# Performance work log

Hardware: AMD Instinct MI355X
Metric: run time of the kernel (lower is better)

Reference implementation:

```python
"""Hybrid decoder trunk: DEPTH layers, each = RMSNorm -> four parallel causal token mixers
(short gated conv, chunked causal spatial-gating MLP, multi-scale trailing-pool mixer,
forgetting attention) fed from ONE combined input projection, each branch lifted to D_MODEL,
merged by per-channel sigmoid gates, ONE output projection, residual add; then
RMSNorm -> PEER product-key single-neuron expert FFN, residual add. Final RMSNorm.
Input x: (BATCH, SEQ, D_MODEL) float32. Output: (BATCH, SEQ, D_MODEL).
"""
import jax, jax.numpy as jnp
from jax import lax

D_MODEL = 2048
BATCH = 1
SEQ = 8192
DEPTH = 4

HEAD_DIM = 128
GROUPS = 4
BRANCH_W = GROUPS * HEAD_DIM
N_BRANCH = 4
CONV_W = 3
CHUNK = 128
POOL_WINDOWS = (2, 4, 8, 16)
Q_BLOCK = 128
PEER_HEADS = 8
PEER_KEYS = 128
PEER_N = PEER_KEYS * PEER_KEYS
PEER_DKEY = 256
PEER_HALF = PEER_DKEY // 2
PEER_TOPK = 16
TOKEN_BLOCK = 128
EPS = 1e-6

OFF_A = 0
OFF_B = OFF_A + 3 * BRANCH_W
OFF_C = OFF_B + 2 * BRANCH_W
OFF_D = OFF_C + BRANCH_W
OFF_G = OFF_D + 3 * BRANCH_W + GROUPS


def rmsnorm(x, g):
    xf = x.astype(jnp.float32)
    y = xf * lax.rsqrt(jnp.mean(xf * xf, axis=-1, keepdims=True) + EPS)
    return (y * g.astype(jnp.float32)).astype(x.dtype)


def short_conv_mixer(cols, conv_w):
    b, c, h = jnp.split(cols, 3, axis=-1)
    z = c * h
    kern = conv_w[:, None, :].astype(z.dtype)
    y = lax.conv_general_dilated(z, kern, window_strides=(1,), padding=((CONV_W - 1, 0),),
                                 dimension_numbers=('NWC', 'WIO', 'NWC'),
                                 feature_group_count=BRANCH_W)
    return b * y


def sgu_mixer(cols, norm_g, w_s, bias):
    zc = jax.nn.gelu(cols)
    u, v = jnp.split(zc, 2, axis=-1)
    v = rmsnorm(v, norm_g)
    bsz, s, _ = v.shape
    v = v.reshape(bsz, s // CHUNK, CHUNK, GROUPS, HEAD_DIM)
    mask = jnp.tril(jnp.ones((CHUNK, CHUNK), dtype=bool))
    w = jnp.where(mask[None], w_s, 0).astype(v.dtype)
    sv = jnp.einsum('gts,bcsgd->bctgd', w, v) + bias.T[:, :, None].astype(v.dtype)
    return u * sv.reshape(bsz, s, BRANCH_W)


def pool_mixer(p, pool_w, scale):
    bsz, s, _ = p.shape
    pf = p.astype(jnp.float32)
    cs = jnp.concatenate([jnp.zeros((bsz, 1, BRANCH_W), jnp.float32), jnp.cumsum(pf, axis=1)], axis=1)
    t = jnp.arange(1, s + 1, dtype=jnp.float32)
    outs = []
    for g, w in enumerate(POOL_WINDOWS):
        sl = slice(g * HEAD_DIM, (g + 1) * HEAD_DIM)
        csg = cs[..., sl]
        lag = jnp.concatenate([jnp.zeros((bsz, w - 1, HEAD_DIM), jnp.float32), csg[:, :s - w + 1]], axis=1)
        mean = (csg[:, 1:] - lag) / jnp.minimum(t, float(w))[None, :, None]
        outs.append(mean - pf[..., sl])
    pooled = jnp.stack(outs, axis=2).astype(p.dtype)
    y = jnp.einsum('bsgi,gio->bsgo', pooled, pool_w)
    return y.reshape(bsz, s, BRANCH_W) * scale


def forgetting_attention(cols, forget_b):
    bsz, s, _ = cols.shape
    q = cols[..., 0:BRANCH_W].reshape(bsz, s, GROUPS, HEAD_DIM)
    k = cols[..., BRANCH_W:2 * BRANCH_W].reshape(bsz, s, GROUPS, HEAD_DIM)
    v = cols[..., 2 * BRANCH_W:3 * BRANCH_W].reshape(bsz, s, GROUPS, HEAD_DIM)
    f_logit = cols[..., 3 * BRANCH_W:].astype(jnp.float32) + forget_b.astype(jnp.float32)
    F = jnp.cumsum(jax.nn.log_sigmoid(f_logit), axis=1)
    Fk = jnp.transpose(F, (0, 2, 1))
    nblk = s // Q_BLOCK
    qb = q.reshape(bsz, nblk, Q_BLOCK, GROUPS, HEAD_DIM).transpose(1, 0, 2, 3, 4)
    Fb = F.reshape(bsz, nblk, Q_BLOCK, GROUPS).transpose(1, 0, 3, 2)
    key_pos = jnp.arange(s)
    scale = HEAD_DIM ** -0.5

    def block(args):
        q_i, F_i, i = args
        qpos = i * Q_BLOCK + jnp.arange(Q_BLOCK)
        sc = jnp.einsum('bqhd,bkhd->bhqk', q_i, k).astype(jnp.float32) * scale
        sc = sc + F_i[..., None] - Fk[:, :, None, :]
        sc = jnp.where((qpos[:, None] >= key_pos[None, :])[None, None], sc, -jnp.inf)
        pr = jax.nn.softmax(sc, axis=-1).astype(v.dtype)
        return jnp.einsum('bhqk,bkhd->bqhd', pr, v)

    o = lax.map(block, (qb, Fb, jnp.arange(nblk)))
    return o.transpose(1, 0, 2, 3, 4).reshape(bsz, s, BRANCH_W)


def peer_ffn(h, wq, keys, u_tab, v_tab):
    bsz, s, d = h.shape
    q = (h @ wq).reshape(bsz, s, PEER_HEADS, 2, PEER_HALF)
    sc = jnp.einsum('bshpc,hpnc->bshpn', q, keys).astype(jnp.float32)
    vals, idx = lax.top_k(sc, PEER_TOPK)
    cand = vals[..., 0, :, None] + vals[..., 1, None, :]
    cand_idx = idx[..., 0, :, None] * PEER_KEYS + idx[..., 1, None, :]
    kk = PEER_TOPK * PEER_TOPK
    top_vals, top_pos = lax.top_k(cand.reshape(bsz, s, PEER_HEADS, kk), PEER_TOPK)
    expert = jnp.take_along_axis(cand_idx.reshape(bsz, s, PEER_HEADS, kk), top_pos, axis=-1)
    gate = jax.nn.softmax(top_vals, axis=-1).astype(h.dtype)
    nblk = (bsz * s) // TOKEN_BLOCK
    hb = h.reshape(nblk, TOKEN_BLOCK, d)
    eb = expert.reshape(nblk, TOKEN_BLOCK, PEER_HEADS, PEER_TOPK)
    gb = gate.reshape(nblk, TOKEN_BLOCK, PEER_HEADS, PEER_TOPK)

    def block(args):
        h_i, e_i, g_i = args
        u = u_tab[e_i]
        a = g_i * jax.nn.gelu(jnp.einsum('td,thkd->thk', h_i, u))
        return jnp.einsum('thk,thkd->td', a, v_tab[e_i])

    out = lax.map(block, (hb, eb, gb))
    return out.reshape(bsz, s, d)


def setup_inputs(seed: int = 0) -> dict:
    key = jax.random.key(seed)
    ks = jax.random.split(key, 24)
    f32 = jnp.float32
    nrm = lambda k, shape, sc: jax.random.normal(k, shape, f32) * sc
    D = D_MODEL
    x = nrm(ks[0], (BATCH, SEQ, D), 1.0)
    norm1_g = 1.0 + nrm(ks[1], (DEPTH, D), 0.05)
    w_mix = nrm(ks[2], (DEPTH, D, OFF_D + 3 * BRANCH_W), D ** -0.5)
    w_fg = nrm(ks[3], (DEPTH, D, GROUPS), 0.1 * D ** -0.5)
    w_gate = nrm(ks[4], (DEPTH, D, N_BRANCH * D), D ** -0.5)
    w_in = jnp.concatenate([w_mix, w_fg, w_gate], axis=-1)
    conv_w = nrm(ks[5], (DEPTH, CONV_W, BRANCH_W), CONV_W ** -0.5)
    sgu_norm_g = 1.0 + nrm(ks[6], (DEPTH, BRANCH_W), 0.05)
    sgu_w = nrm(ks[7], (DEPTH, GROUPS, CHUNK, CHUNK), CHUNK ** -0.5)
    sgu_b = 1.0 + nrm(ks[8], (DEPTH, GROUPS, CHUNK), 0.1)
    pool_w = nrm(ks[9], (DEPTH, GROUPS, HEAD_DIM, HEAD_DIM), HEAD_DIM ** -0.5)
    pool_scale = 1.0 + nrm(ks[10], (DEPTH, BRANCH_W), 0.1)
    forget_b = 2.0 + nrm(ks[11], (DEPTH, GROUPS), 0.5)
    w_branch = nrm(ks[12], (DEPTH, N_BRANCH, BRANCH_W, D), BRANCH_W ** -0.5)
    w_out = nrm(ks[13], (DEPTH, D, D), D ** -0.5)
    norm2_g = 1.0 + nrm(ks[14], (DEPTH, D), 0.05)
    peer_wq = nrm(ks[15], (DEPTH, D, PEER_HEADS * PEER_DKEY), D ** -0.5)
    peer_keys = nrm(ks[16], (DEPTH, PEER_HEADS, 2, PEER_KEYS, PEER_HALF), PEER_HALF ** -0.5)
    peer_u = nrm(ks[17], (DEPTH, PEER_N, D), D ** -0.5)
    peer_v = nrm(ks[18], (DEPTH, PEER_N, D), (PEER_HEADS * PEER_TOPK) ** -0.5)
    final_g = 1.0 + nrm(ks[19], (D,), 0.05)
    return {"x": x, "norm1_g": norm1_g, "w_in": w_in, "conv_w": conv_w,
            "sgu_norm_g": sgu_norm_g, "sgu_w": sgu_w, "sgu_b": sgu_b,
            "pool_w": pool_w, "pool_scale": pool_scale, "forget_b": forget_b,
            "w_branch": w_branch, "w_out": w_out, "norm2_g": norm2_g,
            "peer_wq": peer_wq, "peer_keys": peer_keys, "peer_u": peer_u,
            "peer_v": peer_v, "final_g": final_g}


def reference(x, norm1_g, w_in, conv_w, sgu_norm_g, sgu_w, sgu_b, pool_w, pool_scale,
              forget_b, w_branch, w_out, norm2_g, peer_wq, peer_keys, peer_u, peer_v, final_g):
    bsz, s, d = x.shape
    h = x
    for l in range(DEPTH):
        xn = rmsnorm(h, norm1_g[l])
        z = xn @ w_in[l]
        oa = short_conv_mixer(z[..., OFF_A:OFF_B], conv_w[l])
        ob = sgu_mixer(z[..., OFF_B:OFF_C], sgu_norm_g[l], sgu_w[l], sgu_b[l])
        oc = pool_mixer(z[..., OFF_C:OFF_D], pool_w[l], pool_scale[l])
        od = forgetting_attention(z[..., OFF_D:OFF_G], forget_b[l])
        branches = jnp.stack([oa, ob, oc, od], axis=2)
        gates = jax.nn.sigmoid(z[..., OFF_G:].reshape(bsz, s, N_BRANCH, d))
        y = jnp.einsum('bsnm,nmd->bsnd', branches, w_branch[l])
        merged = jnp.einsum('bsnd,bsnd->bsd', gates, y)
        h = h + merged @ w_out[l]
        h = h + peer_ffn(rmsnorm(h, norm2_g[l]), peer_wq[l], peer_keys[l], peer_u[l], peer_v[l])
    return rmsnorm(h, final_g)
```

## Files before the change

kernel.hip:

```cpp
#include <hip/hip_runtime.h>
#include <cstdio>
#include <cstdint>

#define LAS __attribute__((address_space(3)))
#define GAS __attribute__((address_space(1)))
typedef unsigned short bf16_t;
typedef short bf16x8 __attribute__((ext_vector_type(8)));
typedef short s16x4 __attribute__((ext_vector_type(4)));
typedef float f32x2 __attribute__((ext_vector_type(2)));
typedef float f32x4 __attribute__((ext_vector_type(4)));
typedef float f32x16 __attribute__((ext_vector_type(16)));
typedef unsigned u32x2 __attribute__((ext_vector_type(2)));
typedef unsigned u32x4 __attribute__((ext_vector_type(4)));
typedef long i64x2 __attribute__((ext_vector_type(2)));

#ifndef N_LAUNCH_MODE
#define N_LAUNCH_MODE 1
#endif

constexpr int SEQ = 8192, DM = 2048, DEPTH = 4, BWID = 512;
constexpr int NMIX = 4608, NGATE = 8192, NIN = 12800, INCOLS = 12804;
constexpr int PEER_N = 16384;
constexpr float A_SCALE = 64.f;
constexpr float V_SCALE = 16.f;
constexpr float U_SCALE = 64.f;
constexpr int C_A = 0, C_B = 1536, C_C = 2560, C_Q = 3072, C_K = 3584, C_V = 4096;
constexpr float EPS = 1e-6f;
constexpr int NTHREADS = 512, NWAVES = 8;

constexpr size_t al256(size_t x) { return (x + 255) & ~(size_t)255; }
constexpr size_t WS_CTL = 0, CTL_BYTES = 1u << 20;
constexpr size_t WS_WIN = WS_CTL + CTL_BYTES;
constexpr size_t WS_WB = WS_WIN + (size_t)DEPTH * NIN * DM * 2;
constexpr size_t WS_WO = WS_WB + (size_t)DEPTH * 4 * DM * BWID * 2;
constexpr size_t WS_WQ = WS_WO + (size_t)DEPTH * DM * DM * 2;
constexpr size_t WS_KEYS = WS_WQ + (size_t)DEPTH * DM * DM * 2;
constexpr size_t WS_U = WS_KEYS + (size_t)DEPTH * 8 * 2 * 128 * 128 * 2;
constexpr size_t WS_V = WS_U + (size_t)DEPTH * PEER_N * DM * 2;
constexpr size_t WS_SGUW = WS_V + (size_t)DEPTH * PEER_N * DM * 2;
constexpr size_t WS_POOLW = WS_SGUW + (size_t)DEPTH * 4 * 128 * 128 * 2;
constexpr size_t WS_WFG = WS_POOLW + (size_t)DEPTH * 4 * 128 * 128 * 2;
constexpr size_t WS_H = WS_WFG + (size_t)DEPTH * 4 * DM * 4;
constexpr size_t WS_MACC = WS_H + (size_t)SEQ * DM * 4;
constexpr size_t WS_XN = WS_MACC + (size_t)SEQ * DM * 4;
constexpr size_t WS_ZMIX = WS_XN + (size_t)SEQ * DM * 2;
constexpr size_t WS_ZGATE = WS_ZMIX + (size_t)SEQ * NMIX * 2;
constexpr size_t WS_BR = WS_ZGATE + (size_t)SEQ * NGATE * 2;
constexpr size_t WS_MERGED = WS_BR + (size_t)SEQ * DM * 2;
constexpr size_t WS_Q = WS_MERGED + (size_t)SEQ * DM * 2;
constexpr size_t WS_FLOG = WS_Q + (size_t)SEQ * DM * 2;
constexpr size_t WS_F = WS_FLOG + (size_t)SEQ * 4 * 4;
constexpr size_t WS_PIDX = WS_F + (size_t)SEQ * 4 * 4;
constexpr size_t WS_PGATE = WS_PIDX + (size_t)SEQ * 128 * 4;
constexpr size_t WS_PQ = WS_PGATE + (size_t)SEQ * 128 * 4;
constexpr size_t WS_AB = WS_PQ + (size_t)8 * SEQ * 128 * 4;
constexpr size_t WS_HN8 = WS_AB + (size_t)SEQ * 128 * 2;
constexpr size_t WS_SSQP = WS_HN8 + (size_t)SEQ * DM;
constexpr size_t WS_RS2 = WS_SSQP + (size_t)SEQ * 32 * 4;
constexpr size_t WS_END = WS_RS2 + (size_t)SEQ * 4;
static_assert(WS_WB % 256 == 0 && WS_U % 256 == 0 && WS_H % 256 == 0 && WS_ZMIX % 256 == 0 && WS_F % 256 == 0, "ws alignment");

constexpr int LDS_BYTES = 155648;
constexpr int LDS_BARW = LDS_BYTES - 64;

struct Params {
    const float *x, *norm1_g, *w_in, *conv_w, *sgu_norm_g, *sgu_w, *sgu_b, *pool_w, *pool_scale, *forget_b, *w_branch, *w_out, *norm2_g, *peer_wq, *peer_keys, *peer_u, *peer_v, *final_g;
    float* out;
    bf16_t *WinT, *WbT, *WoT, *WqT, *keysB, *uS, *vS, *sguW, *poolWT;
    float *wfg, *h, *macc, *flog, *F, *pgate, *pq;
    bf16_t* aB;
    unsigned char *uS8, *vS8, *hn8, *aB8;
    float *ssqp, *rs2;
    bf16_t *xn, *zmix, *br, *merged, *q;
    bf16_t* po;
    unsigned char* zgate;
    int* pidx;
    unsigned* ctl;
};
struct Args { const float* in[18]; float* out; unsigned char* ws; int ph_lo, ph_hi; };
constexpr int TPW = 16;
constexpr int LDS_PTAB = LDS_BYTES - 256;
constexpr int LDS_RSTAB = 135168;
constexpr int LDS_MISC = LDS_BYTES - 512;
constexpr int CW_MIXQ = 8192;
constexpr int CW_KN = 12288;
constexpr int CW_QCNT = 16384;

__device__ __forceinline__ unsigned f2bf(float f) { unsigned u = __float_as_uint(f); return (u + 0x7fffu + ((u >> 16) & 1u)) >> 16; }
__device__ __forceinline__ unsigned pk2(float lo, float hi) { return f2bf(lo) | (f2bf(hi) << 16); }
__device__ __forceinline__ float bflo(unsigned w) { return __uint_as_float(w << 16); }
__device__ __forceinline__ float bfhi(unsigned w) { return __uint_as_float(w & 0xffff0000u); }
__device__ __forceinline__ float bf1(bf16_t v) { return __uint_as_float((unsigned)v << 16); }
__device__ __forceinline__ unsigned cvtpk(float lo, float hi) { unsigned r; asm volatile("v_cvt_pk_bf16_f32 %0, %1, %2" : "=v"(r) : "v"(lo), "v"(hi)); return r; }
__device__ __forceinline__ float clamp8(float x) { return fminf(fmaxf(x, -448.f), 448.f); }
__device__ __forceinline__ float gelu_t(float x) {
    const float u = x + 0.044715f * x * x * x;
    const float e = __builtin_amdgcn_exp2f(-2.3022081985f * u);
    return x * __builtin_amdgcn_rcpf(1.0f + e);
}
__device__ __forceinline__ float sigmoid_f(float x) { return __builtin_amdgcn_rcpf(1.0f + __builtin_amdgcn_exp2f(-1.4426950409f * x)); }
__device__ __forceinline__ float wave_sum(float v) {
#pragma unroll
    for (int o = 1; o < 64; o <<= 1) v += __shfl_xor(v, o);
    return v;
}
__device__ __forceinline__ unsigned xb_xcc_id() { return (unsigned)__builtin_amdgcn_s_getreg((3 << 11) | 20) & 0xFu; }
__device__ __forceinline__ int ltid() { int t = threadIdx.x; asm volatile("" : "+v"(t)); return t; }
__device__ __forceinline__ int lbid() { int b = blockIdx.x; asm volatile("" : "+s"(b)); return b; }
__device__ __forceinline__ f32x4 mfma16(bf16x8 x, bf16x8 y, f32x4 c) { return __builtin_amdgcn_mfma_f32_16x16x32_bf16(x, y, c, 0, 0, 0); }

namespace pg8 {
constexpr int BM = 256, BK = 64, HALF = 128, HTB = HALF * BK * 2, STAGE_BYTES = 8 * HTB, NXCD = 8, WGM = 8;
__host__ __device__ __forceinline__ int lds_byte(int r, int c) { const int st = (r >> 4) * 2 + (c >> 5), rr = r & 15, cc = c & 31, ob = rr * 64 + cc * 2; return st * 1024 + (ob ^ (((ob >> 9) & 1) << 5)); }
__host__ __device__ __forceinline__ void stage_rc(int b, int& R, int& C) { const int st = b / 1024, sb = b % 1024, swz = sb ^ (((sb >> 9) & 1) << 5); R = (st >> 1) * 16 + swz / 64; C = (st & 1) * 32 + (swz % 64) / 2; }
__host__ __device__ __forceinline__ int perm32(int rho) { const int n = rho >> 4, i = rho & 15; return 8 * (i >> 2) + 4 * n + (i & 3); }

struct Unit { int pm, pn, aco, bro; };
struct Gemm { const bf16_t* A; const bf16_t* Bt; int M, N, K, lda, ldb; };

struct StaticOrder {
    int nM, nN, nwg, G, c, i0, imax;
    __host__ __device__ __forceinline__ void init(int M, int N, int G_, int c_) { nM = M / BM; nN = N / BM; nwg = nM * nN; G = G_; c = c_; i0 = 0; imax = 1 << 30; }
    __host__ __device__ __forceinline__ bool next(int i_, Unit& u) const {
        const int i = i_ + i0; if (i >= imax) return false;
        const long L = (long)i * G + c; if (L >= nwg) return false;
        int wgid = (int)L; { const int q = nwg / NXCD, r = nwg % NXCD, xcd = wgid % NXCD, off = wgid / NXCD; wgid = (xcd < r ? xcd * (q + 1) : r * (q + 1) + (xcd - r) * q) + off; }
        const int nig = WGM * nN, gid = wgid / nig, fm = gid * WGM, gsz = (nM - fm) < WGM ? (nM - fm) : WGM;
        u.pm = fm + ((wgid % nig) % gsz); u.pn = (wgid % nig) / gsz; u.aco = 0; u.bro = 0; return true;
    }
};
struct MergeOrder {
    StaticOrder so;
    __host__ __device__ __forceinline__ bool next(int i, Unit& u) const { if (!so.next(i >> 2, u)) return false; const int n = i & 3; u.aco = n * BWID; u.bro = n * DM; return true; }
};

template <class Epi, class Sched>
__device__ __forceinline__ void gemm_phase(LAS unsigned char* lds, const Gemm g, const Sched& S, const Epi& E) {
    const int tid = ltid(), wid = __builtin_amdgcn_readfirstlane(tid >> 6), lane = tid & 63, wr = wid >> 2, wc = wid & 3, fr = lane & 15, fq = lane >> 4;
    const int K = g.K, nt = K / BK;
    unsigned voffA[2], voffB[2];
#pragma unroll
    for (int i = 0; i < 2; ++i) { int R, C; stage_rc(tid * 16 + i * 8192, R, C); const int Rb = Epi::PERM ? ((R & ~31) + perm32(R & 31)) : R;
        voffA[i] = (unsigned)(R * g.lda + C) * 2u; voffB[i] = (unsigned)(Rb * g.ldb + C) * 2u; }
    const size_t kstep = (size_t)(BK * 2);
    const size_t hstepA = (size_t)HALF * g.lda * 2, hstepB = (size_t)HALF * g.ldb * 2;
    const unsigned ldsw = (unsigned)wid * 1024u;
    const int aoff = lds_byte(wr * 64 + fr, fq * 8), boff = lds_byte(wc * 32 + fr, fq * 8);
#define PG8_UA(u) ((const char*)g.A + ((size_t)(u).pm * BM * g.lda + (size_t)(u).aco) * 2)
#define PG8_UB(u) ((const char*)g.Bt + ((size_t)((u).pn * BM + (u).bro) * g.ldb) * 2)
#define PG8_SA(b, h) (((b) * 2 + (h)) * HTB)
#define PG8_SB(b, h) ((4 + (b) * 2 + (h)) * HTB)
#define PG8_STAGE(bufoff, gbase, voff) do { _Pragma("unroll") for (int _i = 0; _i < 2; ++_i) \
        __builtin_amdgcn_global_load_lds((const unsigned*)((const char*)(gbase) + (voff)[_i]), (LAS unsigned*)(lds + (bufoff) + ldsw + _i * 8192), 16, 0, 0); } while (0)
#define PG8_LDA(dst, b, h) do { _Pragma("unroll") for (int m = 0; m < 4; ++m) _Pragma("unroll") for (int k = 0; k < 2; ++k) dst[m][k] = *(const LAS bf16x8*)(lds + PG8_SA(b, h) + aoff + m * 2048 + k * 1024); } while (0)
#define PG8_LDB(dst, b, h) do { _Pragma("unroll") for (int n = 0; n < 2; ++n) _Pragma("unroll") for (int k = 0; k < 2; ++k) dst[n][k] = *(const LAS bf16x8*)(lds + PG8_SB(b, h) + boff + n * 2048 + k * 1024); } while (0)
#define PG8_MMA(ai, bj, At, Bt) do { __builtin_amdgcn_s_setprio(1); _Pragma("unroll") for (int m = 0; m < 4; ++m) _Pragma("unroll") for (int n = 0; n < 2; ++n) _Pragma("unroll") for (int k = 0; k < 2; ++k) \
        acc[ai][bj][m][n] = __builtin_amdgcn_mfma_f32_16x16x32_bf16(Bt[n][k], At[m][k], acc[ai][bj][m][n], 0, 0, 0); __builtin_amdgcn_s_setprio(0); } while (0)
#define PG8_WAIT_V(n) asm volatile("s_waitcnt vmcnt(" #n ")" ::: "memory")
#define PG8_WAIT_L(n) asm volatile("s_waitcnt lgkmcnt(" #n ")" ::: "memory")
#define PG8_BAR __builtin_amdgcn_s_barrier()
#define PG8_SCHED __builtin_amdgcn_sched_barrier(0)
    Unit cur, nxt; int ui = 0;
    if (!S.next(0, cur)) return;
    f32x4 acc[2][2][4][2];
#pragma unroll
    for (int a = 0; a < 2; ++a)
#pragma unroll
        for (int b = 0; b < 2; ++b)
#pragma unroll
            for (int m = 0; m < 4; ++m)
#pragma unroll
                for (int n = 0; n < 2; ++n) acc[a][b][m][n] = (f32x4){0.f, 0.f, 0.f, 0.f};
    bf16x8 At[4][2], B0[2][2], B1[2][2];
    const char* cA = PG8_UA(cur); const char* cB = PG8_UB(cur);
    PG8_STAGE(PG8_SB(0, 0), cB, voffB); PG8_STAGE(PG8_SB(0, 1), cB + hstepB, voffB); PG8_STAGE(PG8_SA(0, 0), cA, voffA); PG8_STAGE(PG8_SA(0, 1), cA + hstepA, voffA);
    if (wr == 1) PG8_BAR;
    PG8_WAIT_V(2); PG8_BAR;
    PG8_STAGE(PG8_SB(1, 0), cB + kstep, voffB); PG8_STAGE(PG8_SA(1, 0), cA + kstep, voffA); PG8_STAGE(PG8_SB(1, 1), cB + hstepB + kstep, voffB);
    PG8_WAIT_V(6); PG8_BAR;
    for (;;) {
        const bool has_next = S.next(ui + 1, nxt);
        const char* nA = has_next ? PG8_UA(nxt) : cA; const char* nB = has_next ? PG8_UB(nxt) : cB;
        for (int t = 0; t < nt; t += 2) {
            const bool last = (t == nt - 2);
            const char* a1 = cA + (size_t)(t + 1) * kstep;
            const char* a2 = last ? nA : cA + (size_t)(t + 2) * kstep; const char* b2 = last ? nB : cB + (size_t)(t + 2) * kstep;
            const char* a3 = a2 + kstep; const char* b3 = b2 + kstep;
            PG8_LDB(B0, 0, 0); PG8_LDB(B1, 0, 1); PG8_SCHED; PG8_LDA(At, 0, 0); PG8_STAGE(PG8_SA(1, 1), a1 + hstepA, voffA);
            PG8_WAIT_V(8); PG8_WAIT_L(0); PG8_BAR; PG8_MMA(0, 0, At, B0); PG8_MMA(0, 1, At, B1); PG8_BAR; PG8_SCHED;
            PG8_LDA(At, 0, 1); PG8_STAGE(PG8_SB(0, 0), b2, voffB); PG8_STAGE(PG8_SB(0, 1), b2 + hstepB, voffB); PG8_STAGE(PG8_SA(0, 0), a2, voffA);
            PG8_WAIT_V(8); PG8_WAIT_L(0); PG8_BAR; PG8_MMA(1, 0, At, B0); PG8_MMA(1, 1, At, B1); PG8_BAR; PG8_SCHED;
            PG8_LDB(B0, 1, 0); PG8_LDB(B1, 1, 1); PG8_SCHED; PG8_LDA(At, 1, 0); PG8_STAGE(PG8_SA(0, 1), a2 + hstepA, voffA);
            PG8_WAIT_V(8); PG8_WAIT_L(0); PG8_BAR; PG8_MMA(0, 0, At, B0); PG8_MMA(0, 1, At, B1); PG8_BAR; PG8_SCHED;
            PG8_LDA(At, 1, 1); PG8_STAGE(PG8_SB(1, 0), b3, voffB); PG8_STAGE(PG8_SB(1, 1), b3 + hstepB, voffB); PG8_STAGE(PG8_SA(1, 0), a3, voffA);
            PG8_WAIT_V(8); PG8_WAIT_L(0); PG8_BAR; PG8_MMA(1, 0, At, B0); PG8_MMA(1, 1, At, B1); PG8_BAR; PG8_SCHED;
        }
        if (wr == 0) PG8_BAR;
        bool keep = false;
        if constexpr (Epi::HORNER) keep = E.scale(acc, cur, wr, wc, fr, fq); else E(acc, cur, wr, wc, fr, fq);
        if (!has_next) break;
        if (!keep) {
#pragma unroll
        for (int a = 0; a < 2; ++a)
#pragma unroll
            for (int b = 0; b < 2; ++b)
#pragma unroll
                for (int m = 0; m < 4; ++m)
#pragma unroll
                    for (int n = 0; n < 2; ++n) acc[a][b][m][n] = (f32x4){0.f, 0.f, 0.f, 0.f};
        }
        cur = nxt; cA = nA; cB = nB; ++ui;
        if (wr == 1) PG8_BAR;
    }
    PG8_WAIT_V(0);
    PG8_BAR;
#undef PG8_UA
#undef PG8_UB
#undef PG8_SA
#undef PG8_SB
#undef PG8_STAGE
#undef PG8_LDA
#undef PG8_LDB
#undef PG8_MMA
#undef PG8_WAIT_V
#undef PG8_WAIT_L
#undef PG8_BAR
#undef PG8_SCHED
}

__device__ __forceinline__ size_t gate_off(int row, int gcol) { return ((size_t)(row >> 4) * (NGATE / 32) + (size_t)(gcol >> 5)) * 512 + (size_t)((row & 15) * 32 + (gcol & 31)); }
struct EpiInproj {
    static constexpr bool PERM = true; static constexpr bool HORNER = false;
    bf16_t* zmix; unsigned char* zgate; unsigned* kn;
    __device__ __forceinline__ void operator()(const f32x4 (&acc)[2][2][4][2], const Unit& u, int wr, int wc, int fr, int fq) const {
        if (u.pn == C_K / BM || u.pn == C_K / BM + 1) {
#pragma unroll
            for (int bj = 0; bj < 2; ++bj) { float mx = 0.f;
#pragma unroll
                for (int ai = 0; ai < 2; ++ai)
#pragma unroll
                    for (int m = 0; m < 4; ++m) { const f32x4 a = acc[ai][bj][m][0], b = acc[ai][bj][m][1];
                        float q2 = (a[0] * a[0] + a[1] * a[1]) + (a[2] * a[2] + a[3] * a[3]) + (b[0] * b[0] + b[1] * b[1]) + (b[2] * b[2] + b[3] * b[3]);
                        q2 += __shfl_xor(q2, 16); q2 += __shfl_xor(q2, 32); mx = fmaxf(mx, q2); }
#pragma unroll
                for (int o = 1; o < 16; o <<= 1) mx = fmaxf(mx, __shfl_xor(mx, o));
                if ((threadIdx.x & 63) == 0) atomicMax(kn + ((u.pn - C_K / BM) * 2 + bj) * 4 + wc, __float_as_uint(mx)); }
        }
        const int row0 = u.pm * BM + wr * 64 + fr; int colt = u.pn * BM; const bool gate = colt >= NMIX;
        if (gate) {
            const int col0 = colt - NMIX + wc * 32 + 8 * fq;
#pragma unroll
            for (int ai = 0; ai < 2; ++ai)
#pragma unroll
                for (int m = 0; m < 4; ++m) { const int grow = row0 + ai * HALF + m * 16;
#pragma unroll
                    for (int bj = 0; bj < 2; ++bj) { const f32x4 v0 = acc[ai][bj][m][0], v1 = acc[ai][bj][m][1]; unsigned w0 = 0u, w1 = 0u;
#pragma unroll
                        for (int e = 0; e < 4; ++e) { w0 = __builtin_amdgcn_cvt_pk_u8_f32(__builtin_truncf(sigmoid_f(v0[e]) * 255.f + 0.5f), e, w0);
                                                      w1 = __builtin_amdgcn_cvt_pk_u8_f32(__builtin_truncf(sigmoid_f(v1[e]) * 255.f + 0.5f), e, w1); }
                        *(u32x2*)(zgate + gate_off(grow, col0 + bj * HALF)) = (u32x2){w0, w1}; } }
            return;
        }
        bf16_t* base = zmix; const int ldc = NMIX;
        const int col0 = colt + wc * 32 + 8 * fq;
#pragma unroll
        for (int ai = 0; ai < 2; ++ai)
#pragma unroll
            for (int m = 0; m < 4; ++m) { bf16_t* rowp = base + (size_t)(row0 + ai * HALF + m * 16) * ldc + col0;
#pragma unroll
                for (int bj = 0; bj < 2; ++bj) { const f32x4 v0 = acc[ai][bj][m][0], v1 = acc[ai][bj][m][1];
                    u32x4 w; w.x = cvtpk(v0[0], v0[1]); w.y = cvtpk(v0[2], v0[3]); w.z = cvtpk(v1[0], v1[1]); w.w = cvtpk(v1[2], v1[3]);
                    *(u32x4*)(rowp + bj * HALF) = w; } }
    }
};
struct EpiBf16 {
    static constexpr bool PERM = true; static constexpr bool HORNER = false;
    bf16_t* O; int ldc;
    __device__ __forceinline__ void operator()(const f32x4 (&acc)[2][2][4][2], const Unit& u, int wr, int wc, int fr, int fq) const {
        const int row0 = u.pm * BM + wr * 64 + fr; const int col0 = u.pn * BM + wc * 32 + 8 * fq;
#pragma unroll
        for (int ai = 0; ai < 2; ++ai)
#pragma unroll
            for (int m = 0; m < 4; ++m) { bf16_t* rowp = O + (size_t)(row0 + ai * HALF + m * 16) * ldc + col0;
#pragma unroll
                for (int bj = 0; bj < 2; ++bj) { const f32x4 v0 = acc[ai][bj][m][0], v1 = acc[ai][bj][m][1];
                    u32x4 w; w.x = cvtpk(v0[0], v0[1]); w.y = cvtpk(v0[2], v0[3]); w.z = cvtpk(v1[0], v1[1]); w.w = cvtpk(v1[2], v1[3]);
                    *(u32x4*)(rowp + bj * HALF) = w; } }
    }
};
struct EpiMerge {
    static constexpr bool PERM = true; static constexpr bool HORNER = true;
    const unsigned char* G; bf16_t* merged;
    __device__ __forceinline__ bool scale(f32x4 (&acc)[2][2][4][2], const Unit& u, int wr, int wc, int fr, int fq) const {
        const int n = u.aco >> 9; const int col0 = u.pn * BM + wc * 32 + 8 * fq; const bool last = (n == 3);
#pragma unroll
        for (int ai = 0; ai < 2; ++ai) {
            u32x2 gw[4][2], gx[4][2];
#pragma unroll
            for (int m = 0; m < 4; ++m) { const int r = u.pm * BM + ai * HALF + wr * 64 + m * 16 + fr;
#pragma unroll
                for (int bj = 0; bj < 2; ++bj) { const int c = col0 + bj * HALF;
                    gw[m][bj] = *(const u32x2*)(G + gate_off(r, n * DM + c));
                    gx[m][bj] = last ? gw[m][bj] : *(const u32x2*)(G + gate_off(r, (n + 1) * DM + c)); } }
#pragma unroll
            for (int m = 0; m < 4; ++m) { const int r = u.pm * BM + ai * HALF + wr * 64 + m * 16 + fr;
#pragma unroll
                for (int bj = 0; bj < 2; ++bj) { const int c = col0 + bj * HALF; const u32x2 g = gw[m][bj], x = gx[m][bj];
                    f32x4 v0 = acc[ai][bj][m][0], v1 = acc[ai][bj][m][1];
#pragma unroll
                    for (int e = 0; e < 4; ++e) {
                        const float k0 = fmaxf((float)((g.x >> (8 * e)) & 0xffu), 1.f), k1 = fmaxf((float)((g.y >> (8 * e)) & 0xffu), 1.f);
                        const float d0 = last ? (1.f / 255.f) : __builtin_amdgcn_rcpf(fmaxf((float)((x.x >> (8 * e)) & 0xffu), 1.f));
                        const float d1 = last ? (1.f / 255.f) : __builtin_amdgcn_rcpf(fmaxf((float)((x.y >> (8 * e)) & 0xffu), 1.f));
                        v0[e] *= k0 * d0; v1[e] *= k1 * d1; }
                    if (last) { u32x4 w; w.x = cvtpk(v0[0], v0[1]); w.y = cvtpk(v0[2], v0[3]); w.z = cvtpk(v1[0], v1[1]); w.w = cvtpk(v1[2], v1[3]);
                        *(u32x4*)(merged + (size_t)r * DM + c) = w; }
                    else { acc[ai][bj][m][0] = v0; acc[ai][bj][m][1] = v1; } } }
        }
        return !last;
    }
};
struct EpiResNorm {
    static constexpr bool PERM = true; static constexpr bool HORNER = false;
    const float* base; const bf16_t* po; float* h; const float* gain; bf16_t* xn; unsigned char* hn8; float* part;
    __device__ __forceinline__ void operator()(const f32x4 (&acc)[2][2][4][2], const Unit& u, int wr, int wc, int fr, int fq) const {
        const int col0 = u.pn * BM + wc * 32 + 8 * fq;
        f32x4 gv[2][2];
#pragma unroll
        for (int bj = 0; bj < 2; ++bj) { gv[bj][0] = *(const f32x4*)(gain + col0 + bj * HALF); gv[bj][1] = *(const f32x4*)(gain + col0 + bj * HALF + 4); }
#pragma unroll
        for (int ai = 0; ai < 2; ++ai)
#pragma unroll
            for (int mp2 = 0; mp2 < 2; ++mp2) {
                f32x4 bv[2][2][2]; u32x4 pv[2][2];
#pragma unroll
                for (int mm = 0; mm < 2; ++mm) { const int r = u.pm * BM + ai * HALF + wr * 64 + (mp2 * 2 + mm) * 16 + fr;
#pragma unroll
                    for (int bj = 0; bj < 2; ++bj) { const f32x4* bp = (const f32x4*)(base + (size_t)r * DM + col0 + bj * HALF); bv[mm][bj][0] = bp[0]; bv[mm][bj][1] = bp[1];
                        pv[mm][bj] = (u32x4){0u, 0u, 0u, 0u}; if (po) pv[mm][bj] = *(const u32x4*)(po + (size_t)r * DM + col0 + bj * HALF); } }
#pragma unroll
                for (int mm = 0; mm < 2; ++mm) { const int m = mp2 * 2 + mm; const int r = u.pm * BM + ai * HALF + wr * 64 + m * 16 + fr; float q2 = 0.f;
#pragma unroll
                    for (int bj = 0; bj < 2; ++bj) { const size_t off = (size_t)r * DM + col0 + bj * HALF; const u32x4 pw_ = pv[mm][bj];
                        const f32x4 v0 = bv[mm][bj][0] + acc[ai][bj][m][0] + (f32x4){bflo(pw_.x), bfhi(pw_.x), bflo(pw_.y), bfhi(pw_.y)}, v1 = bv[mm][bj][1] + acc[ai][bj][m][1] + (f32x4){bflo(pw_.z), bfhi(pw_.z), bflo(pw_.w), bfhi(pw_.w)};
                        f32x4* hp = (f32x4*)(h + off); hp[0] = v0; hp[1] = v1;
                        q2 += (v0[0] * v0[0] + v0[1] * v0[1]) + (v0[2] * v0[2] + v0[3] * v0[3]) + (v1[0] * v1[0] + v1[1] * v1[1]) + (v1[2] * v1[2] + v1[3] * v1[3]);
                        const f32x4 y0 = v0 * gv[bj][0], y1 = v1 * gv[bj][1];
                        u32x4 w; w.x = cvtpk(y0[0], y0[1]); w.y = cvtpk(y0[2], y0[3]); w.z = cvtpk(y1[0], y1[1]); w.w = cvtpk(y1[2], y1[3]);
                        *(u32x4*)(xn + off) = w;
                        int f0 = __builtin_amdgcn_cvt_pk_fp8_f32(clamp8(y0[0]), clamp8(y0[1]), 0, false); f0 = __builtin_amdgcn_cvt_pk_fp8_f32(clamp8(y0[2]), clamp8(y0[3]), f0, true);
                        int f1 = __builtin_amdgcn_cvt_pk_fp8_f32(clamp8(y1[0]), clamp8(y1[1]), 0, false); f1 = __builtin_amdgcn_cvt_pk_fp8_f32(clamp8(y1[2]), clamp8(y1[3]), f1, true);
                        *(u32x2*)(hn8 + off) = (u32x2){(unsigned)f0, (unsigned)f1}; }
                    q2 += __shfl_xor(q2, 16); q2 += __shfl_xor(q2, 32);
                    if (fq == 0) part[(size_t)r * 32 + u.pn * 4 + wc] = q2; }
            }
    }
};
__device__ __forceinline__ float row_rs(const float* part, int r) {
    const f32x4* pp = (const f32x4*)(part + (size_t)r * 32); float s = 0.f;
#pragma unroll
    for (int k = 0; k < 8; ++k) { const f32x4 v = pp[k]; s += v[0]; s += v[1]; s += v[2]; s += v[3]; }
    return __builtin_amdgcn_rsqf(s * (1.f / DM) + EPS);
}
struct EpiScaleBf16 {
    static constexpr bool PERM = true; static constexpr bool HORNER = false;
    bf16_t* O; int ldc; const float* part; const LAS float* rstab; int tab_pm;
    __device__ __forceinline__ void operator()(const f32x4 (&acc)[2][2][4][2], const Unit& u, int wr, int wc, int fr, int fq) const {
        const int row0 = u.pm * BM + wr * 64 + fr; const int col0 = u.pn * BM + wc * 32 + 8 * fq;
#pragma unroll
        for (int ai = 0; ai < 2; ++ai)
#pragma unroll
            for (int m = 0; m < 4; ++m) { const int r = row0 + ai * HALF + m * 16; bf16_t* rowp = O + (size_t)r * ldc + col0;
                const float rs = (u.pm == tab_pm) ? rstab[r - u.pm * BM] : row_rs(part, r);
#pragma unroll
                for (int bj = 0; bj < 2; ++bj) { const f32x4 v0 = acc[ai][bj][m][0] * rs, v1 = acc[ai][bj][m][1] * rs;
                    u32x4 w; w.x = cvtpk(v0[0], v0[1]); w.y = cvtpk(v0[2], v0[3]); w.z = cvtpk(v1[0], v1[1]); w.w = cvtpk(v1[2], v1[3]);
                    *(u32x4*)(rowp + bj * HALF) = w; } }
    }
};
}

namespace fa {
constexpr float SCALE = 0.08838834764831845f, INV_SCALE = 11.313708498984761f, THR = 8.f;
constexpr int QBLK = 32, KVBLK = 64, QB = 256;
constexpr int SHM_V = KVBLK * 128 * 2, SHM_K = KVBLK * 128 * 2;
constexpr int OFF_V = 0, OFF_K = 2 * SHM_V, OFF_FK = OFF_K + 2 * SHM_K, OFF_WS = OFF_FK + 2 * 64 * 4;
#define KSWZ(row, colB) ((row) * 256 + ((colB) ^ (((row) & 7) << 4)))
#define SBAR() __builtin_amdgcn_sched_barrier(0)
__device__ __forceinline__ int v_st(int k, int c) { const int kk = (k & ~0xC) | ((k & 4) << 1) | ((k & 8) >> 1); return ((kk >> 3) * 4 + (c >> 5)) * 512 + ((kk & 7) * 32 + (c & 31)) * 2; }
__device__ __forceinline__ int v_rd_base(int lane) { return ((lane & 3) << 3) | (((lane >> 2) & 3) << 6) | (((lane >> 4) & 1) << 5) | (((lane >> 5) & 1) << 8); }
constexpr int v_rd_off(int d0, int ks, int half) { return d0 * 512 + ks * 4096 + half * 2048; }
__device__ __forceinline__ int crow(int r, int hi) { return (r & 3) + 8 * (r >> 2) + 4 * hi; }
__device__ __forceinline__ void mask_tile(f32x16& p0, f32x16& p1, int dq) {
    const float NEG = -__builtin_inff();
#pragma unroll
    for (int r = 0; r < 16; ++r) {
        const int c = (r & 3) + 8 * (r >> 2);
        if (dq - c < 0) p0[r] = NEG;
        if (dq - c - 32 < 0) p1[r] = NEG;
    }
}
__device__ __forceinline__ void partialSM(f32x16& p0, f32x16& p1, float& m_reg, float& mn, float& alpha) {
    float pmax = p0[0];
#pragma unroll
    for (int r = 1; r < 16; ++r) pmax = fmaxf(pmax, p0[r]);
#pragma unroll
    for (int r = 0; r < 16; ++r) pmax = fmaxf(pmax, p1[r]);
    { auto rr = __builtin_amdgcn_permlane32_swap(__float_as_uint(pmax), __float_as_uint(pmax), false, false);
      pmax = fmaxf(__uint_as_float(rr[0]), __uint_as_float(rr[1])); }
    constexpr float C2 = 1.4426950408889634f * SCALE;
    if (__builtin_expect(__all((pmax - m_reg) * SCALE <= THR), 1)) { mn = m_reg; alpha = 1.f; }
    else { mn = fmaxf(m_reg, pmax); alpha = __builtin_amdgcn_exp2f((m_reg - mn) * C2); m_reg = mn; }
    const float mnL = -mn * C2;
#pragma unroll
    for (int r = 0; r < 16; ++r) p0[r] = fmaf(p0[r], C2, mnL);
#pragma unroll
    for (int r = 0; r < 16; ++r) p1[r] = fmaf(p1[r], C2, mnL);
#pragma unroll
    for (int r = 0; r < 16; ++r) p0[r] = __builtin_amdgcn_exp2f(p0[r]);
}
__device__ __forceinline__ void finishSM(f32x16& p0, f32x16& p1, float alpha, float& l_reg, bf16x8& pa0, bf16x8& pa1, bf16x8& pa2, bf16x8& pa3) {
#pragma unroll
    for (int r = 0; r < 16; ++r) p1[r] = __builtin_amdgcn_exp2f(p1[r]);
    float ps = 0;
#pragma unroll
    for (int r = 0; r < 16; ++r) ps += p0[r];
#pragma unroll
    for (int r = 0; r < 16; ++r) ps += p1[r];
    { auto rr = __builtin_amdgcn_permlane32_swap(__float_as_uint(ps), __float_as_uint(ps), false, false);
      ps = __uint_as_float(rr[0]) + __uint_as_float(rr[1]); }
    l_reg = l_reg * alpha + ps;
#define PK4(P, B_, OUT) do { unsigned a0 = cvtpk(P[B_+0], P[B_+1]), a1 = cvtpk(P[B_+2], P[B_+3]);                          \
        unsigned b0 = cvtpk(P[B_+4], P[B_+5]), b1 = cvtpk(P[B_+6], P[B_+7]);                                             \
        auto r0 = __builtin_amdgcn_permlane32_swap(a0, b0, false, false); auto r1 = __builtin_amdgcn_permlane32_swap(a1, b1, false, false); \
        u32x4 w = {r0[0], r1[0], r0[1], r1[1]}; OUT = *reinterpret_cast<bf16x8*>(&w); } while (0)
    PK4(p0, 0, pa0); PK4(p0, 8, pa1); PK4(p1, 0, pa2); PK4(p1, 8, pa3);
#undef PK4
}
__device__ __forceinline__ void qkt(f32x16& p0, f32x16& p1, const LAS char* kbuf, const LAS float* fk, float Fq, int r32, int hi, const bf16x8* qr) {
#pragma unroll
    for (int a = 0; a < 4; ++a) { const f32x4 f0 = *(const LAS f32x4*)(fk + 8 * a + 4 * hi), f1 = *(const LAS f32x4*)(fk + 32 + 8 * a + 4 * hi);
#pragma unroll
        for (int b = 0; b < 4; ++b) { p0[4 * a + b] = (Fq - f0[b]) * INV_SCALE; p1[4 * a + b] = (Fq - f1[b]) * INV_SCALE; } }
    const LAS char* kb[4];
#pragma unroll
    for (int dd = 0; dd < 4; ++dd) kb[dd] = kbuf + KSWZ(r32, (dd * 16 + hi * 8) * 2);
#pragma unroll
    for (int d0 = 0; d0 < 8; ++d0) { const LAS char* a = kb[d0 & 3] + (d0 >> 2) * 128;
        bf16x8 b0 = *reinterpret_cast<const LAS bf16x8*>(a);
        bf16x8 b1 = *reinterpret_cast<const LAS bf16x8*>(a + 32 * 256);
        p0 = __builtin_amdgcn_mfma_f32_32x32x16_bf16(b0, qr[d0], p0, 0, 0, 0);
        p1 = __builtin_amdgcn_mfma_f32_32x32x16_bf16(b1, qr[d0], p1, 0, 0, 0); }
}
__device__ __forceinline__ void pv_tile(f32x16* o, int vb0, bf16x8 pa0, bf16x8 pa1, bf16x8 pa2, bf16x8 pa3) {
#define TRRD(dst, off) asm volatile("ds_read_b64_tr_b16 %0, %1 offset:%2" : "=&v"(dst) : "v"(vb0), "i"(off) : "memory")
#define PV_D0(d0) do { s16x4 l0, l1, l2, l3, h0, h1, h2, h3; constexpr int b_ = v_rd_off(d0, 0, 0); \
        TRRD(l0, b_); TRRD(h0, b_ + 2048); TRRD(l1, b_ + 4096); TRRD(h1, b_ + 6144); TRRD(l2, b_ + 8192); TRRD(h2, b_ + 10240); TRRD(l3, b_ + 12288); TRRD(h3, b_ + 14336); \
        asm volatile("s_waitcnt lgkmcnt(0)" ::: "memory"); SBAR();   \
        o[d0] = __builtin_amdgcn_mfma_f32_32x32x16_bf16(pa0, (bf16x8){l0[0], l0[1], l0[2], l0[3], h0[0], h0[1], h0[2], h0[3]}, o[d0], 0, 0, 0);   \
        o[d0] = __builtin_amdgcn_mfma_f32_32x32x16_bf16(pa1, (bf16x8){l1[0], l1[1], l1[2], l1[3], h1[0], h1[1], h1[2], h1[3]}, o[d0], 0, 0, 0);   \
        o[d0] = __builtin_amdgcn_mfma_f32_32x32x16_bf16(pa2, (bf16x8){l2[0], l2[1], l2[2], l2[3], h2[0], h2[1], h2[2], h2[3]}, o[d0], 0, 0, 0);   \
        o[d0] = __builtin_amdgcn_mfma_f32_32x32x16_bf16(pa3, (bf16x8){l3[0], l3[1], l3[2], l3[3], h3[0], h3[1], h3[2], h3[3]}, o[d0], 0, 0, 0); } while (0)
    PV_D0(0); PV_D0(1); PV_D0(2); PV_D0(3);
#undef PV_D0
#undef TRRD
}
__device__ __forceinline__ void attn_unit(const bf16_t* __restrict__ zmix, const float* __restrict__ Fh, bf16_t* __restrict__ br, int g, int qb, float kn2, LAS char* lds) {
    const int tid = ltid(), wid = __builtin_amdgcn_readfirstlane(tid >> 6), lane = tid & 63, r32 = lane & 31, hi = lane >> 5;
    const bf16_t* Zq = zmix + C_Q + g * 128; const bf16_t* Zk = zmix + C_K + g * 128; const bf16_t* Zv = zmix + C_V + g * 128;
    const int P0 = qb * QB, j_hi = (P0 + QB) / KVBLK;
    const int qlo = P0 + wid * QBLK, qm = qlo + r32 - 4 * hi;
    LAS char* V_lds = lds + OFF_V; LAS char* K_lds = lds + OFF_K; LAS float* FK_lds = (LAS float*)(lds + OFF_FK);
    LAS float* wsf = (LAS float*)(lds + OFF_WS) + wid * 64; LAS float* li_l = wsf; LAS float* al_l = wsf + 32;
    bf16x8 qr[8];
#pragma unroll
    for (int d0 = 0; d0 < 8; ++d0) qr[d0] = *(const bf16x8*)(Zq + (size_t)(qlo + r32) * NMIX + d0 * 16 + hi * 8);
    const float Fq = Fh[qlo + r32];
    int j_lo; float qrow2;
    {
        float qs = 0.f;
#pragma unroll
        for (int d0 = 0; d0 < 8; ++d0)
#pragma unroll
            for (int e = 0; e < 8; ++e) { const float v = bf1((bf16_t)qr[d0][e]); qs = fmaf(v, v, qs); }
        { auto rr = __builtin_amdgcn_permlane32_swap(__float_as_uint(qs), __float_as_uint(qs), false, false); qs = __uint_as_float(rr[0]) + __uint_as_float(rr[1]); }
        qrow2 = qs;
#pragma unroll
        for (int o_ = 1; o_ < 32; o_ <<= 1) qs = fmaxf(qs, __shfl_xor(qs, o_));
        LAS float* red = (LAS float*)(lds + OFF_WS);
        __syncthreads();
        if (lane == 0) red[wid] = qs;
        __syncthreads();
        float qn2 = red[0];
#pragma unroll
        for (int w = 1; w < 8; ++w) qn2 = fmaxf(qn2, red[w]);
        const float B2 = 2.f * sqrtf(qn2 * kn2) * SCALE * 1.01f + 0.5f;
        const float thr = -18.f - B2 - Fh[P0];
        const int ndiag0 = P0 / KVBLK;
        int cntskip = 0;
        if (tid < 128) { const bool sk = (tid < ndiag0) && (-Fh[tid * KVBLK + KVBLK - 1] < thr); const unsigned long long bal = __ballot(sk); cntskip = __popcll(bal); }
        __syncthreads();
        if (tid == 0 || tid == 64) red[8 + (tid >> 6)] = (float)cntskip;
        __syncthreads();
        j_lo = (int)(red[8] + red[9]);
        __syncthreads();
    }
    float m_reg = -1e30f, l_reg = 0.f; f32x16 o[4];
#pragma unroll
    for (int d = 0; d < 4; ++d)
#pragma unroll
        for (int r = 0; r < 16; ++r) o[d][r] = 0.f;
    const int sr = tid >> 4, sc = (tid & 15) * 8, vst0 = v_st(sr, sc), vst1 = v_st(32 + sr, sc), kws = KSWZ(sr, sc * 2);
    const int vbase = (int)(uintptr_t)V_lds + v_rd_base(lane);
    bf16x8 st_k0, st_k1, st_v0, st_v1; float st_f = 0.f;
#define SLOAD(kb) do { st_k0 = *(const bf16x8*)(Zk + (size_t)((kb) + sr) * NMIX + sc); st_k1 = *(const bf16x8*)(Zk + (size_t)((kb) + 32 + sr) * NMIX + sc); \
                       st_v0 = *(const bf16x8*)(Zv + (size_t)((kb) + sr) * NMIX + sc); st_v1 = *(const bf16x8*)(Zv + (size_t)((kb) + 32 + sr) * NMIX + sc); \
                       if (tid < 64) st_f = Fh[(kb) + tid]; } while (0)
#define SWRITE(bf) do { *(LAS bf16x8*)(K_lds + (bf) * SHM_K + kws) = st_k0; *(LAS bf16x8*)(K_lds + (bf) * SHM_K + kws + 32 * 256) = st_k1; \
                        *(LAS bf16x8*)(V_lds + (bf) * SHM_V + vst0) = st_v0; *(LAS bf16x8*)(V_lds + (bf) * SHM_V + vst1) = st_v1; \
                        if (tid < 64) FK_lds[(bf) * 64 + tid] = st_f; } while (0)
    const float cbase = -(sqrtf(qrow2 * kn2) * SCALE * 1.01f + 0.25f) - Fq;
    LAS float* stopm = (LAS float*)(lds + OFF_WS + 2048);
    __syncthreads();
    int j = j_hi - 1;
    SLOAD(j * KVBLK); SWRITE(0);
    __syncthreads();
    f32x16 p0, p1; float mn, alpha; bf16x8 pa0, pa1, pa2, pa3;
    for (int t = 0;; ++t) {
        const int buf = t & 1, kb = j * KVBLK; const bool has_next = j > j_lo;
        if (has_next) SLOAD(kb - KVBLK);
        if (kb <= qlo + QBLK - 1) {
            qkt(p0, p1, K_lds + buf * SHM_K, FK_lds + buf * 64, Fq, r32, hi, qr);
            if (kb + KVBLK - 1 > qlo) mask_tile(p0, p1, qm - kb);
            partialSM(p0, p1, m_reg, mn, alpha);
            if (__any(alpha < 1.f)) { if (hi == 0) al_l[r32] = alpha; asm volatile("s_waitcnt lgkmcnt(0)" ::: "memory");
#pragma unroll
                for (int d_ = 0; d_ < 4; ++d_)
#pragma unroll
                    for (int r = 0; r < 16; ++r) o[d_][r] *= al_l[crow(r, hi)]; }
            finishSM(p0, p1, alpha, l_reg, pa0, pa1, pa2, pa3);
            pv_tile(o, vbase + buf * SHM_V, pa0, pa1, pa2, pa3);
        }
        float cm = fmaf(m_reg, SCALE, cbase);
#pragma unroll
        for (int o_ = 1; o_ < 32; o_ <<= 1) cm = fminf(cm, __shfl_xor(cm, o_));
        if (lane == 0) stopm[buf * 8 + wid] = cm;
        if (has_next) SWRITE(buf ^ 1);
        __syncthreads();
        if (!has_next) break;
        float cmin = stopm[buf * 8];
#pragma unroll
        for (int w = 1; w < 8; ++w) cmin = fminf(cmin, stopm[buf * 8 + w]);
        if (cmin >= 18.f - FK_lds[(buf ^ 1) * 64 + 63]) break;
        --j;
    }
#undef SLOAD
#undef SWRITE
    if (hi == 0) li_l[r32] = l_reg; asm volatile("s_waitcnt lgkmcnt(0)" ::: "memory");
    float rli[16];
#pragma unroll
    for (int r = 0; r < 16; ++r) rli[r] = __builtin_amdgcn_rcpf(li_l[crow(r, hi)]);
    bf16_t* Ow = br + (size_t)qlo * DM + 3 * BWID + g * 128;
#pragma unroll
    for (int r = 0; r < 16; ++r) { const int orow = crow(r, hi);
#pragma unroll
        for (int d0 = 0; d0 < 4; ++d0) { const float v = o[d0][r] * rli[r]; const float vn = __shfl_xor(v, 1);
            if ((r32 & 1) == 0) *(unsigned*)(Ow + (size_t)orow * DM + d0 * 32 + r32) = cvtpk(v, vn); } }
}
}

namespace mix {
constexpr int VR_STRIDE = 520;
constexpr int PL_STRIDE = 520;
__device__ __forceinline__ void unpk8(const u32x4 w, float (&f)[8]) { f[0] = bflo(w.x); f[1] = bfhi(w.x); f[2] = bflo(w.y); f[3] = bfhi(w.y); f[4] = bflo(w.z); f[5] = bfhi(w.z); f[6] = bflo(w.w); f[7] = bfhi(w.w); }
__device__ __forceinline__ void conv_item(const Params& p, int l, int t0) {
    const int tid = ltid(), cc = tid & 63, tg = tid >> 6, c = cc * 8, tf = t0 + tg * 16;
    const float* cw = p.conv_w + (size_t)l * 3 * BWID + c;
    float w[3][8];
#pragma unroll
    for (int j = 0; j < 3; ++j) { const f32x4 a = *(const f32x4*)(cw + j * BWID), b = *(const f32x4*)(cw + j * BWID + 4);
        w[j][0] = a[0]; w[j][1] = a[1]; w[j][2] = a[2]; w[j][3] = a[3]; w[j][4] = b[0]; w[j][5] = b[1]; w[j][6] = b[2]; w[j][7] = b[3]; }
    const bf16_t* zb = p.zmix + C_A + c; const bf16_t* zc = zb + BWID; const bf16_t* zh = zb + 2 * BWID;
    float z2[8], z1[8];
    { u32x4 c2 = {0u, 0u, 0u, 0u}, h2 = c2, c1 = c2, h1 = c2;
      if (tf >= 2) { c2 = *(const u32x4*)(zc + (size_t)(tf - 2) * NMIX); h2 = *(const u32x4*)(zh + (size_t)(tf - 2) * NMIX); }
      if (tf >= 1) { c1 = *(const u32x4*)(zc + (size_t)(tf - 1) * NMIX); h1 = *(const u32x4*)(zh + (size_t)(tf - 1) * NMIX); }
      float a[8], b[8]; unpk8(c2, a); unpk8(h2, b);
#pragma unroll
      for (int e = 0; e < 8; ++e) z2[e] = a[e] * b[e];
      unpk8(c1, a); unpk8(h1, b);
#pragma unroll
      for (int e = 0; e < 8; ++e) z1[e] = a[e] * b[e]; }
#pragma unroll 1
    for (int hb = 0; hb < 2; ++hb) {
        u32x4 cv[8], hv[8], bv[8];
#pragma unroll
        for (int i = 0; i < 8; ++i) { const size_t ro = (size_t)(tf + hb * 8 + i) * NMIX; cv[i] = *(const u32x4*)(zc + ro); hv[i] = *(const u32x4*)(zh + ro); bv[i] = *(const u32x4*)(zb + ro); }
#pragma unroll
        for (int i = 0; i < 8; ++i) { float a[8], b[8], g[8], y[8]; unpk8(cv[i], a); unpk8(hv[i], b); unpk8(bv[i], g);
#pragma unroll
            for (int e = 0; e < 8; ++e) { const float z0 = a[e] * b[e]; y[e] = g[e] * (w[0][e] * z2[e] + w[1][e] * z1[e] + w[2][e] * z0); z2[e] = z1[e]; z1[e] = z0; }
            u32x4 o; o.x = pk2(y[0], y[1]); o.y = pk2(y[2], y[3]); o.z = pk2(y[4], y[5]); o.w = pk2(y[6], y[7]);
            *(u32x4*)(p.br + (size_t)(tf + hb * 8 + i) * DM + c) = o; }
    }
}
__device__ __forceinline__ void sgu_item(const Params& p, int l, int t0, LAS unsigned char* lds) {
    const int tid = ltid(), wid = __builtin_amdgcn_readfirstlane(tid >> 6), lane = tid & 63, fr = lane & 15, fq = lane >> 4;
    LAS bf16_t* VR = (LAS bf16_t*)lds;
    __syncthreads();
    {
        const float* ngp = p.sgu_norm_g + (size_t)l * BWID + 8 * lane; const f32x4 n0 = *(const f32x4*)ngp, n1 = *(const f32x4*)(ngp + 4);
        const float ng[8] = {n0[0], n0[1], n0[2], n0[3], n1[0], n1[1], n1[2], n1[3]};
        u32x4 zr[16];
#pragma unroll
        for (int i = 0; i < 16; ++i) zr[i] = *(const u32x4*)(p.zmix + (size_t)(t0 + wid * 16 + i) * NMIX + C_B + BWID + 8 * lane);
#pragma unroll
        for (int i = 0; i < 16; ++i) { float v[8]; unpk8(zr[i], v); float ss = 0.f;
#pragma unroll
            for (int e = 0; e < 8; ++e) { v[e] = gelu_t(v[e]); ss += v[e] * v[e]; }
            const float rstd = __builtin_amdgcn_rsqf(wave_sum(ss) * (1.f / BWID) + EPS);
            u32x4 o; o.x = pk2(v[0] * rstd * ng[0], v[1] * rstd * ng[1]); o.y = pk2(v[2] * rstd * ng[2], v[3] * rstd * ng[3]);
            o.z = pk2(v[4] * rstd * ng[4], v[5] * rstd * ng[5]); o.w = pk2(v[6] * rstd * ng[6], v[7] * rstd * ng[7]);
            *(LAS u32x4*)(VR + (wid * 16 + i) * VR_STRIDE + 8 * lane) = o; }
    }
    __syncthreads();
    const int g = wid >> 1, dh = wid & 1;
    const int q4 = (lane & 15) >> 2, pl = lane & 3;
    const int vb0 = (int)(uintptr_t)VR + (fq * 8 + q4) * (VR_STRIDE * 2) + (g * 128 + dh * 64 + pl * 4) * 2, vb1 = vb0 + 64 * VR_STRIDE * 2;
    bf16x8 X[4][4];
#define TRX(dst, base, off) asm volatile("ds_read_b64_tr_b16 %0, %1 offset:%2" : "=&v"(dst) : "v"(base), "i"(off) : "memory")
#pragma unroll
    for (int xb = 0; xb < 4; ++xb)
#pragma unroll
        for (int ks = 0; ks < 4; ++ks) { s16x4 lo, hi; constexpr int RB = VR_STRIDE * 2;
            if (ks < 2) { TRX(lo, vb0, xb * 32 + (ks & 1) * 32 * RB); TRX(hi, vb0, xb * 32 + (ks & 1) * 32 * RB + 4 * RB); }
            else        { TRX(lo, vb1, xb * 32 + (ks & 1) * 32 * RB); TRX(hi, vb1, xb * 32 + (ks & 1) * 32 * RB + 4 * RB); }
            asm volatile("s_waitcnt lgkmcnt(0)" ::: "memory");
            X[xb][ks] = (bf16x8){lo[0], lo[1], lo[2], lo[3], hi[0], hi[1], hi[2], hi[3]}; }
#undef TRX
    const bf16_t* W = p.sguW + ((size_t)l * 4 + g) * 128 * 128;
    const float* bias = p.sgu_b + ((size_t)l * 4 + g) * 128;
#pragma unroll 1
    for (int tp = 0; tp < 4; ++tp) {
        bf16x8 Y[2][4]; u32x2 uw[2][4]; float bs[2];
#pragma unroll
        for (int h2 = 0; h2 < 2; ++h2) { const int t = (tp * 2 + h2) * 16 + fr; bs[h2] = bias[t];
#pragma unroll
            for (int ks = 0; ks < 4; ++ks) Y[h2][ks] = *(const bf16x8*)(W + (size_t)t * 128 + ks * 32 + fq * 8);
#pragma unroll
            for (int xb = 0; xb < 4; ++xb) uw[h2][xb] = *(const u32x2*)(p.zmix + (size_t)(t0 + t) * NMIX + C_B + g * 128 + dh * 64 + xb * 16 + 4 * fq); }
#pragma unroll
        for (int h2 = 0; h2 < 2; ++h2) { const int t = (tp * 2 + h2) * 16 + fr;
            f32x4 acc[4];
#pragma unroll
            for (int xb = 0; xb < 4; ++xb) acc[xb] = (f32x4){0.f, 0.f, 0.f, 0.f};
#pragma unroll
            for (int ks = 0; ks < 4; ++ks)
#pragma unroll
                for (int xb = 0; xb < 4; ++xb) acc[xb] = mfma16(X[xb][ks], Y[h2][ks], acc[xb]);
#pragma unroll
            for (int xb = 0; xb < 4; ++xb) { const int c = g * 128 + dh * 64 + xb * 16 + 4 * fq; const u32x2 u_ = uw[h2][xb];
                const float u0 = gelu_t(bflo(u_.x)), u1 = gelu_t(bfhi(u_.x)), u2 = gelu_t(bflo(u_.y)), u3 = gelu_t(bfhi(u_.y));
                u32x2 o; o.x = pk2(u0 * (acc[xb][0] + bs[h2]), u1 * (acc[xb][1] + bs[h2])); o.y = pk2(u2 * (acc[xb][2] + bs[h2]), u3 * (acc[xb][3] + bs[h2]));
                *(u32x2*)(p.br + (size_t)(t0 + t) * DM + BWID + c) = o; } }
    }
}
template <int W>
__device__ __forceinline__ void pool_fill(const bf16_t* zmix, LAS bf16_t* PL, int t0, int th, int lane) {
    constexpr int G = (W == 2) ? 0 : (W == 4) ? 1 : (W == 8) ? 2 : 3;
    const int ccl = lane & 15, ts = lane >> 4, c = G * 128 + ccl * 8;
#pragma unroll 1
    for (int hp = 0; hp < 2; ++hp) {
        const int tl0 = th * 64 + ts * 16 + hp * 8, ta0 = t0 + tl0;
        u32x4 R[8 + W - 1];
#pragma unroll
        for (int k = 0; k < 8 + W - 1; ++k) { const int ta = ta0 - (W - 1) + k; R[k] = (u32x4){0u, 0u, 0u, 0u}; if (ta >= 0) R[k] = *(const u32x4*)(zmix + (size_t)ta * NMIX + C_C + c); }
        float s[8];
#pragma unroll
        for (int e = 0; e < 8; ++e) s[e] = 0.f;
#pragma unroll
        for (int k = 0; k < W - 1; ++k) { float f[8]; unpk8(R[k], f);
#pragma unroll
            for (int e = 0; e < 8; ++e) s[e] += f[e]; }
#pragma unroll
        for (int i = 0; i < 8; ++i) { float f[8], d[8]; unpk8(R[W - 1 + i], f); unpk8(R[i], d);
            const int ta = ta0 + i; const float inv = 1.f / (float)((ta + 1 < W) ? ta + 1 : W);
            float o[8];
#pragma unroll
            for (int e = 0; e < 8; ++e) { s[e] += f[e]; o[e] = s[e] * inv - f[e]; s[e] -= d[e]; }
            u32x4 w; w.x = pk2(o[0], o[1]); w.y = pk2(o[2], o[3]); w.z = pk2(o[4], o[5]); w.w = pk2(o[6], o[7]);
            *(LAS u32x4*)(PL + (tl0 + i) * PL_STRIDE + c) = w; }
    }
}
__device__ __forceinline__ void pool_item(const Params& p, int l, int t0, LAS unsigned char* lds) {
    const int tid = ltid(), wid = __builtin_amdgcn_readfirstlane(tid >> 6), lane = tid & 63, fr = lane & 15, fq = lane >> 4;
    LAS bf16_t* PL = (LAS bf16_t*)lds;
    const int g = wid >> 1, oh = wid & 1;
    const bf16_t* WT = p.poolWT + ((size_t)l * 4 + g) * 128 * 128;
    __syncthreads();
    {
        const int gg = wid & 3, th = wid >> 2;
        if (gg == 0) pool_fill<2>(p.zmix, PL, t0, th, lane); else if (gg == 1) pool_fill<4>(p.zmix, PL, t0, th, lane);
        else if (gg == 2) pool_fill<8>(p.zmix, PL, t0, th, lane); else pool_fill<16>(p.zmix, PL, t0, th, lane);
    }
    bf16x8 X[4][4];
#pragma unroll
    for (int xb = 0; xb < 4; ++xb)
#pragma unroll
        for (int ks = 0; ks < 4; ++ks) X[xb][ks] = *(const bf16x8*)(WT + (size_t)(oh * 64 + xb * 16 + fr) * 128 + ks * 32 + fq * 8);
    __syncthreads();
    const float* sc = p.pool_scale + (size_t)l * BWID + g * 128;
    f32x4 sv[4];
#pragma unroll
    for (int xb = 0; xb < 4; ++xb) sv[xb] = *(const f32x4*)(sc + oh * 64 + xb * 16 + 4 * fq);
#pragma unroll 2
    for (int tb = 0; tb < 8; ++tb) {
        f32x4 acc[4];
#pragma unroll
        for (int xb = 0; xb < 4; ++xb) acc[xb] = (f32x4){0.f, 0.f, 0.f, 0.f};
#pragma unroll
        for (int ks = 0; ks < 4; ++ks) { const bf16x8 Y = *(const LAS bf16x8*)(PL + (tb * 16 + fr) * PL_STRIDE + g * 128 + ks * 32 + fq * 8);
#pragma unroll
            for (int xb = 0; xb < 4; ++xb) acc[xb] = mfma16(X[xb][ks], Y, acc[xb]); }
        const int t = tb * 16 + fr;
#pragma unroll
        for (int xb = 0; xb < 4; ++xb) { const int o0 = oh * 64 + xb * 16 + 4 * fq;
            u32x2 o; o.x = pk2(acc[xb][0] * sv[xb][0], acc[xb][1] * sv[xb][1]); o.y = pk2(acc[xb][2] * sv[xb][2], acc[xb][3] * sv[xb][3]);
            *(u32x2*)(p.br + (size_t)(t0 + t) * DM + 2 * BWID + g * 128 + o0) = o; }
    }
}
}

template <bool FORGET>
__device__ __forceinline__ void norm_phase(const Params& p, int l, const float* hsrc, const bf16_t* po, const float* gain, int gw, int ngw, int lane) {
    f32x4 gv[8], wf[4][8];
#pragma unroll
    for (int j = 0; j < 8; ++j) { gv[j] = ((const f32x4*)gain)[lane + 64 * j];
        if (FORGET) {
#pragma unroll
            for (int g = 0; g < 4; ++g) wf[g][j] = ((const f32x4*)(p.wfg + ((size_t)l * 4 + g) * DM))[lane + 64 * j]; } }
    for (int t = gw; t < SEQ; t += ngw) {
        const f32x4* hr = (const f32x4*)(hsrc + (size_t)t * DM) + lane;
        f32x4 v[8]; float ss = 0.f;
#pragma unroll
        for (int j = 0; j < 8; ++j) v[j] = hr[64 * j];
        if (po) {
#pragma unroll
            for (int j = 0; j < 8; ++j) { const u32x2 w = ((const u32x2*)(po + (size_t)t * DM))[lane + 64 * j]; v[j][0] += bflo(w.x); v[j][1] += bfhi(w.x); v[j][2] += bflo(w.y); v[j][3] += bfhi(w.y); } }
#pragma unroll
        for (int j = 0; j < 8; ++j) ss += (v[j][0] * v[j][0] + v[j][1] * v[j][1]) + (v[j][2] * v[j][2] + v[j][3] * v[j][3]);
        const float rstd = __builtin_amdgcn_rsqf(wave_sum(ss) * (1.f / DM) + EPS);
        float fd[4] = {0.f, 0.f, 0.f, 0.f};
        u32x2* o8 = (u32x2*)(p.xn + (size_t)t * DM) + lane;
#pragma unroll
        for (int j = 0; j < 8; ++j) { const f32x4 y = v[j] * rstd * gv[j];
            u32x2 w; w.x = pk2(y[0], y[1]); w.y = pk2(y[2], y[3]); o8[64 * j] = w;
            if (!FORGET) { int f8 = __builtin_amdgcn_cvt_pk_fp8_f32(clamp8(y[0]), clamp8(y[1]), 0, false); f8 = __builtin_amdgcn_cvt_pk_fp8_f32(clamp8(y[2]), clamp8(y[3]), f8, true);
                ((unsigned*)(p.hn8 + (size_t)t * DM))[lane + 64 * j] = (unsigned)f8; }
            if (FORGET) {
#pragma unroll
                for (int g = 0; g < 4; ++g) fd[g] += (y[0] * wf[g][j][0] + y[1] * wf[g][j][1]) + (y[2] * wf[g][j][2] + y[3] * wf[g][j][3]); } }
        if (FORGET) {
#pragma unroll
            for (int g = 0; g < 4; ++g) { const float z = wave_sum(fd[g]) + p.forget_b[l * 4 + g];
                const float ls = fminf(z, 0.f) - log1pf(__expf(-fabsf(z)));
                if (lane == 0) p.flog[(size_t)t * 4 + g] = ls; } }
    }
}
__device__ __forceinline__ void final_norm_phase(const Params& p, int gw, int ngw, int lane) {
    for (int t = gw; t < SEQ; t += ngw) {
        const f32x4* hr = (const f32x4*)(p.h + (size_t)t * DM) + lane;
        f32x4 v[8]; float ss = 0.f;
#pragma unroll
        for (int j = 0; j < 8; ++j) { v[j] = hr[64 * j]; const u32x2 w = ((const u32x2*)(p.po + (size_t)t * DM))[lane + 64 * j];
            v[j][0] += bflo(w.x); v[j][1] += bfhi(w.x); v[j][2] += bflo(w.y); v[j][3] += bfhi(w.y);
            ss += (v[j][0] * v[j][0] + v[j][1] * v[j][1]) + (v[j][2] * v[j][2] + v[j][3] * v[j][3]); }
        const float rstd = __builtin_amdgcn_rsqf(wave_sum(ss) * (1.f / DM) + EPS);
        f32x4* o = (f32x4*)(p.out + (size_t)t * DM) + lane;
#pragma unroll
        for (int j = 0; j < 8; ++j) o[64 * j] = v[j] * rstd * ((const f32x4*)p.final_g)[lane + 64 * j];
    }
}
__device__ __forceinline__ void cumsum_head(const Params& p, int g, LAS unsigned char* lds) {
    LAS float* part = (LAS float*)lds;
    const int tid = ltid(), lane = tid & 63, wid = tid >> 6;
    float v[16]; float s = 0.f;
#pragma unroll
    for (int j = 0; j < 16; ++j) { v[j] = p.flog[(size_t)(tid * 16 + j) * 4 + g]; s += v[j]; }
    float x = s;
#pragma unroll
    for (int o = 1; o < 64; o <<= 1) { const float y = __shfl_up(x, o); if (lane >= o) x += y; }
    __syncthreads();
    if (lane == 63) part[wid] = x;
    __syncthreads();
    float pre = x - s;
    for (int w = 0; w < wid; ++w) pre += part[w];
#pragma unroll
    for (int j = 0; j < 16; ++j) { pre += v[j]; p.F[(size_t)g * SEQ + tid * 16 + j] = pre; }
    __syncthreads();
}
__device__ __forceinline__ void knorm_phase(const Params& p, int l, int gw, int ngw, int lane) {
    float mx = 0.f;
#pragma unroll 4
    for (int t = gw; t < SEQ; t += ngw) {
        const u32x4 w = *(const u32x4*)(p.zmix + (size_t)t * NMIX + C_K + lane * 8);
        float s = bflo(w.x) * bflo(w.x) + bfhi(w.x) * bfhi(w.x) + bflo(w.y) * bflo(w.y) + bfhi(w.y) * bfhi(w.y)
                + bflo(w.z) * bflo(w.z) + bfhi(w.z) * bfhi(w.z) + bflo(w.w) * bflo(w.w) + bfhi(w.w) * bfhi(w.w);
#pragma unroll
        for (int o = 1; o < 16; o <<= 1) s += __shfl_xor(s, o);
        mx = fmaxf(mx, s);
    }
    if ((lane & 15) == 0) atomicMax(p.ctl + CW_KN + l * 4 + (lane >> 4), __float_as_uint(mx));
}

namespace pro { __device__ __forceinline__ void conv_share(const Params& p, int L, int half, LAS unsigned char* lds); }
namespace peer {
constexpr int S_STRIDE = 129, TL_STRIDE = 17;
constexpr int OFF_TL = 256 * S_STRIDE * 4;
__device__ __forceinline__ float pack_f(float v, unsigned idx, unsigned mask) { return __uint_as_float((__float_as_uint(v) & ~mask) | idx); }
#define CEX_DESC(x, y) do { const float hi_ = fmaxf((x), (y)), lo_ = fminf((x), (y)); (x) = hi_; (y) = lo_; } while (0)
__device__ __forceinline__ void sort16_desc(float (&a)[16]) {
#pragma unroll
    for (int k = 2; k <= 16; k <<= 1)
#pragma unroll
        for (int j = k >> 1; j > 0; j >>= 1)
#pragma unroll
            for (int i = 0; i < 16; ++i) { const int l = i ^ j; if (l > i) { if ((i & k) == 0 || k == 16) { if (k == 16 || (i & k) == 0) CEX_DESC(a[i], a[l]); } else CEX_DESC(a[l], a[i]); } }
}
__device__ __forceinline__ void merge16_desc(float (&r)[16], const float (&c)[16]) {
#pragma unroll
    for (int i = 0; i < 16; ++i) r[i] = fmaxf(r[i], c[15 - i]);
#pragma unroll
    for (int j = 8; j > 0; j >>= 1)
#pragma unroll
        for (int i = 0; i < 16; ++i) { const int l = i ^ j; if (l > i) CEX_DESC(r[i], r[l]); }
}
__device__ __forceinline__ void topk_item(const Params& p, int l, int t0, int hd, LAS unsigned char* lds) {
    const int tid = ltid(), wid = __builtin_amdgcn_readfirstlane(tid >> 6), lane = tid & 63, fr = lane & 15, fq = lane >> 4;
    LAS float* Sc = (LAS float*)lds; LAS float* TL = (LAS float*)(lds + OFF_TL);
    __syncthreads();
    {
        const int pp = wid >> 2, nq = wid & 3;
        const bf16_t* kb = p.keysB + (((size_t)l * 8 + hd) * 2 + pp) * 128 * 128;
        const bf16_t* qb = p.q + (size_t)t0 * DM + hd * 256 + pp * 128;
        bf16x8 X[2][4];
#pragma unroll
        for (int xb = 0; xb < 2; ++xb)
#pragma unroll
            for (int ks = 0; ks < 4; ++ks) X[xb][ks] = *(const bf16x8*)(kb + (size_t)(nq * 32 + xb * 16 + fr) * 128 + ks * 32 + fq * 8);
        bf16x8 Yq[8][4];
#pragma unroll
        for (int tb = 0; tb < 8; ++tb)
#pragma unroll
            for (int ks = 0; ks < 4; ++ks) Yq[tb][ks] = *(const bf16x8*)(qb + (size_t)(tb * 16 + fr) * DM + ks * 32 + fq * 8);
#pragma unroll
        for (int tb = 0; tb < 8; ++tb) {
            f32x4 acc[2] = {(f32x4){0.f, 0.f, 0.f, 0.f}, (f32x4){0.f, 0.f, 0.f, 0.f}};
#pragma unroll
            for (int ks = 0; ks < 4; ++ks) { const bf16x8 Y = Yq[tb][ks];
                acc[0] = mfma16(X[0][ks], Y, acc[0]); acc[1] = mfma16(X[1][ks], Y, acc[1]); }
            LAS float* row = Sc + (pp * 128 + tb * 16 + fr) * S_STRIDE + nq * 32 + 4 * fq;
#pragma unroll
            for (int xb = 0; xb < 2; ++xb)
#pragma unroll
                for (int r = 0; r < 4; ++r) row[xb * 16 + r] = acc[xb][r];
        }
    }
    __syncthreads();
    if (tid < 256) {
        const LAS float* row = Sc + tid * S_STRIDE;
        float L[16];
#pragma unroll
        for (int i = 0; i < 16; ++i) L[i] = pack_f(row[i], (unsigned)i, 127u);
        sort16_desc(L);
#pragma unroll 1
        for (int ch = 1; ch < 8; ++ch) { float C[16];
#pragma unroll
            for (int i = 0; i < 16; ++i) C[i] = pack_f(row[ch * 16 + i], (unsigned)(ch * 16 + i), 127u);
            sort16_desc(C); merge16_desc(L, C); }
#pragma unroll
        for (int i = 0; i < 16; ++i) TL[tid * TL_STRIDE + i] = L[i];
    }
    __syncthreads();
    if (tid < 128) {
        const LAS float* A = TL + tid * TL_STRIDE; const LAS float* B = TL + (128 + tid) * TL_STRIDE;
        float av[16], bv[16];
#pragma unroll
        for (int i = 0; i < 16; ++i) { av[i] = __uint_as_float(__float_as_uint(A[i]) & ~127u); bv[i] = __uint_as_float(__float_as_uint(B[i]) & ~127u); }
        float L[16];
        {   float cand[64]; int nc = 0;
#pragma unroll
            for (int a = 0; a < 16; ++a)
#pragma unroll
                for (int b = 0; b < 16; ++b) if ((a + 1) * (b + 1) <= 16) { cand[nc] = pack_f(av[a] + bv[b], (unsigned)(a * 16 + b), 255u); ++nc; }
#pragma unroll
            for (int i = 50; i < 64; ++i) cand[i] = -__builtin_inff();
#pragma unroll
            for (int i = 0; i < 16; ++i) L[i] = cand[i];
            sort16_desc(L);
#pragma unroll
            for (int ch = 1; ch < 4; ++ch) { float C[16];
#pragma unroll
                for (int i = 0; i < 16; ++i) C[i] = cand[ch * 16 + i];
                sort16_desc(C); merge16_desc(L, C); }
        }
        float val[16]; int ex[16]; float mx = -__builtin_inff();
#pragma unroll
        for (int i = 0; i < 16; ++i) { const unsigned ab = __float_as_uint(L[i]) & 255u; const unsigned ua = __float_as_uint(A[ab >> 4]), ub = __float_as_uint(B[ab & 15]);
            val[i] = __uint_as_float(ua & ~127u) + __uint_as_float(ub & ~127u); ex[i] = (int)((ua & 127u) * 128u + (ub & 127u)); mx = fmaxf(mx, val[i]); }
        float sum = 0.f;
#pragma unroll
        for (int i = 0; i < 16; ++i) { val[i] = __expf(val[i] - mx); sum += val[i]; }
        const float inv = 1.f / sum;
        int* pi = p.pidx + (size_t)(t0 + tid) * 128 + hd * 16; float* pg = p.pgate + (size_t)(t0 + tid) * 128 + hd * 16;
#pragma unroll
        for (int i = 0; i < 16; ++i) { pi[i] = ex[i]; pg[i] = val[i] * inv; }
    }
}
__device__ __forceinline__ void vm_wait_le(int n) {
    if (n >= 19) asm volatile("s_waitcnt vmcnt(19)" ::: "memory");
    else if (n >= 16) asm volatile("s_waitcnt vmcnt(16)" ::: "memory");
    else if (n >= 15) asm volatile("s_waitcnt vmcnt(15)" ::: "memory");
    else if (n >= 12) asm volatile("s_waitcnt vmcnt(12)" ::: "memory");
    else if (n >= 8) asm volatile("s_waitcnt vmcnt(8)" ::: "memory");
    else if (n >= 4) asm volatile("s_waitcnt vmcnt(4)" ::: "memory");
    else asm volatile("s_waitcnt vmcnt(0)" ::: "memory");
}
__device__ __forceinline__ bool claim_item(unsigned* cnt, unsigned nchunk, volatile LAS unsigned* misc, int tid, int& q, int& chunk) {
    __syncthreads();
    if (tid < 64) {
        const unsigned x2 = (xb_xcc_id() & 7u) * 2u; unsigned res = 0xffffffffu;
        unsigned k = misc[1];
        for (int tries = 0; tries < 32; ++tries) {
            const unsigned qx = (x2 + k) & 15u;
            unsigned c = 0u;
            if (tid == 0) c = __hip_atomic_fetch_add(cnt + 64 * qx, 1u, __ATOMIC_RELAXED, __HIP_MEMORY_SCOPE_AGENT);
            c = __builtin_amdgcn_readfirstlane(c);
            if (c < nchunk) { res = (qx << 16) | c; break; }
            unsigned hv = 0xffffffffu;
            if (tid < 16) hv = __hip_atomic_load(cnt + 64 * ((x2 + (unsigned)tid) & 15u), __ATOMIC_RELAXED, __HIP_MEMORY_SCOPE_AGENT);
            const unsigned long long open = __ballot(hv < nchunk) & 0xffffull;
            if (open == 0ull) break;
            k = (unsigned)__builtin_ctzll(open);
        }
        if (tid == 0) { misc[0] = res; misc[1] = k; }
    }
    __syncthreads();
    const unsigned r = misc[0];
    if (r == 0xffffffffu) return false;
    q = (int)(r >> 16); chunk = (int)(r & 0xffffu); return true;
}
__device__ __forceinline__ void gather1_phase(const Params& p, int l, LAS unsigned char* lds, int rep = 0) {
    const int tid = ltid(), wid = __builtin_amdgcn_readfirstlane(tid >> 6), lane = tid & 63, r = lane & 15, c = lane >> 4;
    volatile LAS unsigned* misc = (volatile LAS unsigned*)(lds + LDS_MISC);
    unsigned* cnt = p.ctl + CW_QCNT + ((l * 2 + 0) * 2 + rep) * 16 * 64;
    if (tid == 0) misc[1] = 0u;
    LAS unsigned char* buf = lds + wid * 16384;
    LAS unsigned char* sm = lds + 131072 + wid * 2304;
    const int rowi = lane >> 3, j = lane & 7, fw = rowi >> 1, frd = (r >> 1) & 7;
    const int bk0 = (int)(uintptr_t)buf + r * 128 + ((c ^ frd) * 16), bk1 = (int)(uintptr_t)buf + r * 128 + (((4 + c) ^ frd) * 16);
    float mk[8];
#pragma unroll
    for (int g = 0; g < 8; ++g) mk[g] = ((r >> 1) == g) ? 1.f : 0.f;
    const bool odd = (r & 1) != 0;
    int q, chunk;
    const int cpos = (lbid() >> 3) % 5; bool cpend = (l + 1 < DEPTH) && rep == 0;
    bool dry = false;
    for (int ndone = 0;; ++ndone) {
        if (cpend && (dry || ndone == cpos)) { pro::conv_share(p, l + 1, 0, lds); cpend = false; }
        if (dry) break;
        if (!claim_item(cnt, (unsigned)(SEQ / (8 * TPW)), misc, tid, q, chunk)) { dry = true; if (!cpend) break; continue; }

        const int tw = chunk * (8 * TPW) + wid * TPW;
        float acc[TPW][2];
#pragma unroll
        for (int i = 0; i < TPW; ++i) { acc[i][0] = 0.f; acc[i][1] = 0.f; }
#define G1_DMAQ(Q, EN) do { _Pragma("unroll") for (int nn = 0; nn < 4; ++nn) { const int n = ((Q) & 1) * 4 + nn; const int e = (EN)[(Q) * 4 + nn]; \
                        const unsigned char* src = ub + (unsigned)((unsigned)e * 128u + (unsigned)((j ^ ((n & 1) * 4 + fw)) * 16)); \
                        __builtin_amdgcn_global_load_lds((const unsigned*)src, (LAS unsigned*)(buf + ((Q) >> 1) * 8192 + n * 1024), 16, 0, 0); } } while (0)
#define G1_CQ(Q, H0, H1, I) do { const int gga = ((Q) & 1) * 2, ga = ((Q) >> 1) * 4 + gga;     \
                        const i64x2 A0a = *(const LAS i64x2*)(uintptr_t)(bk0 + ((Q) >> 1) * 8192 + gga * 2048), A1a = *(const LAS i64x2*)(uintptr_t)(bk1 + ((Q) >> 1) * 8192 + gga * 2048); \
                        const i64x2 A0b = *(const LAS i64x2*)(uintptr_t)(bk0 + ((Q) >> 1) * 8192 + gga * 2048 + 2048), A1b = *(const LAS i64x2*)(uintptr_t)(bk1 + ((Q) >> 1) * 8192 + gga * 2048 + 2048); \
                        f32x4 Ca = __builtin_amdgcn_mfma_f32_16x16x32_fp8_fp8(A0a[0], (H0)[0], (f32x4){0.f, 0.f, 0.f, 0.f}, 0, 0, 0); \
                        f32x4 Cb = __builtin_amdgcn_mfma_f32_16x16x32_fp8_fp8(A0b[0], (H0)[0], (f32x4){0.f, 0.f, 0.f, 0.f}, 0, 0, 0); \
                        Ca = __builtin_amdgcn_mfma_f32_16x16x32_fp8_fp8(A0a[1], (H0)[1], Ca, 0, 0, 0); Cb = __builtin_amdgcn_mfma_f32_16x16x32_fp8_fp8(A0b[1], (H0)[1], Cb, 0, 0, 0); \
                        Ca = __builtin_amdgcn_mfma_f32_16x16x32_fp8_fp8(A1a[0], (H1)[0], Ca, 0, 0, 0); Cb = __builtin_amdgcn_mfma_f32_16x16x32_fp8_fp8(A1b[0], (H1)[0], Cb, 0, 0, 0); \
                        Ca = __builtin_amdgcn_mfma_f32_16x16x32_fp8_fp8(A1a[1], (H1)[1], Ca, 0, 0, 0); Cb = __builtin_amdgcn_mfma_f32_16x16x32_fp8_fp8(A1b[1], (H1)[1], Cb, 0, 0, 0); \
                        acc[I][0] = fmaf(mk[ga], odd ? Ca[2] : Ca[0], acc[I][0]); acc[I][1] = fmaf(mk[ga], odd ? Ca[3] : Ca[1], acc[I][1]); \
                        acc[I][0] = fmaf(mk[ga + 1], odd ? Cb[2] : Cb[0], acc[I][0]); acc[I][1] = fmaf(mk[ga + 1], odd ? Cb[3] : Cb[1], acc[I][1]); \
                        asm volatile("s_waitcnt lgkmcnt(0)" ::: "memory"); } while (0)
#define G1_SMALLD(SLOT, TI) do { const int* ip_ = p.pidx + (size_t)(tw + (TI)) * 128 + lane; \
                        __builtin_amdgcn_global_load_lds((const unsigned*)ip_, (LAS unsigned*)(sm + (SLOT) * 768), 4, 0, 0); \
                        __builtin_amdgcn_global_load_lds((const unsigned*)(ip_ + 64), (LAS unsigned*)(sm + (SLOT) * 768 + 256), 4, 0, 0); \
                        __builtin_amdgcn_global_load_lds((const unsigned*)(hs0 + (size_t)(TI) * DM), (LAS unsigned*)(sm + (SLOT) * 768 + 512), 4, 0, 0); } while (0)
#define G1_RDIX(SLOT, EN) do { _Pragma("unroll") for (int m = 0; m < 16; ++m) (EN)[m] = *(const LAS int*)(sm + (SLOT) * 768 + (m * 8 + rowi) * 4); } while (0)
#define G1_RDHY(SLOT, H0, H1) do { H0 = *(const LAS i64x2*)(sm + (SLOT) * 768 + 512 + c * 16); H1 = *(const LAS i64x2*)(sm + (SLOT) * 768 + 512 + 64 + c * 16); } while (0)
        {
            const int s = q;
            const unsigned char* ub = p.uS8 + ((size_t)(l * 16 + s) * PEER_N) * 128;
            const unsigned char* hs0 = p.hn8 + (size_t)tw * DM + s * 128 + (lane & 31) * 4;
            int en[16]; i64x2 hyc0, hyc1;
            G1_SMALLD(0, 0); G1_SMALLD(1, 1);
            asm volatile("s_waitcnt vmcnt(0)" ::: "memory"); __builtin_amdgcn_sched_barrier(0);
            G1_RDIX(0, en);
            G1_DMAQ(0, en); G1_DMAQ(1, en); G1_DMAQ(2, en); G1_DMAQ(3, en);
            __builtin_amdgcn_sched_barrier(0);
#pragma unroll
            for (int i = 0; i < TPW; ++i) {
#pragma unroll
                for (int qq = 0; qq < 4; ++qq) {
                    const int nyoung = 4 * ((3 - qq) + ((i + 1 < TPW) ? qq : 0)) + ((qq > 0 && i + 2 < TPW) ? 3 : 0);
                    vm_wait_le(nyoung); __builtin_amdgcn_sched_barrier(0);
                    if (qq == 0) {
                        G1_RDHY(i % 3, hyc0, hyc1);
                        if (i + 1 < TPW) G1_RDIX((i + 1) % 3, en);
                        if (i + 2 < TPW) G1_SMALLD((i + 2) % 3, i + 2);
                        __builtin_amdgcn_sched_barrier(0); }
                    G1_CQ(qq, hyc0, hyc1, i);
                    if (i + 1 < TPW) G1_DMAQ(qq, en);
                    __builtin_amdgcn_sched_barrier(0);
                }
            }
        }
#undef G1_SMALLD
#undef G1_RDIX
#undef G1_RDHY
#undef G1_DMAQ
#undef G1_CQ
        const int j0 = 16 * (r >> 1) + 4 * c + 2 * (r & 1);
#pragma unroll
        for (int i = 0; i < TPW; ++i) *(unsigned*)((bf16_t*)p.pq + ((size_t)q * SEQ + tw + i) * 128 + j0) = cvtpk(acc[i][0], acc[i][1]);
    }
}
__device__ __forceinline__ void gather_reduce_phase(const Params& p, const float* rs2, size_t gtid, size_t ngt) {
    for (size_t i = gtid; i < (size_t)SEQ * 128 / 4; i += ngt) {
        f32x4 sum = (f32x4){0.f, 0.f, 0.f, 0.f};
#pragma unroll
        for (int q = 0; q < 16; ++q) { const u32x2 w = ((const u32x2*)((const bf16_t*)p.pq + (size_t)q * SEQ * 128))[i]; sum[0] += bflo(w.x); sum[1] += bfhi(w.x); sum[2] += bflo(w.y); sum[3] += bfhi(w.y); }
        sum *= (1.0f / U_SCALE) * rs2[i >> 5];
        const f32x4 g = ((const f32x4*)p.pgate)[i];
        int w = __builtin_amdgcn_cvt_pk_fp8_f32(clamp8(A_SCALE * g[0] * gelu_t(sum[0])), clamp8(A_SCALE * g[1] * gelu_t(sum[1])), 0, false);
        w = __builtin_amdgcn_cvt_pk_fp8_f32(clamp8(A_SCALE * g[2] * gelu_t(sum[2])), clamp8(A_SCALE * g[3] * gelu_t(sum[3])), w, true);
        ((unsigned*)p.aB8)[i] = (unsigned)w;
    }
}
__device__ __forceinline__ void gather2_phase(const Params& p, int l, LAS unsigned char* lds, int rep = 0) {
    bf16_t* podst = p.po + (rep ? (size_t)SEQ * DM : (size_t)0);
    const int tid = ltid(), wid = __builtin_amdgcn_readfirstlane(tid >> 6), lane = tid & 63, r = lane & 15, c = lane >> 4;
    volatile LAS unsigned* misc = (volatile LAS unsigned*)(lds + LDS_MISC);
    unsigned* cnt = p.ctl + CW_QCNT + ((l * 2 + 1) * 2 + rep) * 16 * 64;
    if (tid == 0) misc[1] = 0u;
    LAS unsigned char* buf = lds + wid * 16384;
    LAS unsigned char* sm = lds + 131072 + wid * 2304;
    const int rowi = lane >> 3, j = lane & 7;
    const int fsw = (rowi >> 1) & 3;
    const int tr_r = (lane & 15) >> 1, tr_h = lane & 1;
    int bnb[4];
#pragma unroll
    for (int nb = 0; nb < 4; ++nb) bnb[nb] = (int)(uintptr_t)buf + (c * 8 + tr_r) * 128 + ((nb ^ ((tr_r >> 1) & 3)) * 16) + tr_h * 8;
    int q, chunk;
    const int cpos = (lbid() >> 3) % 5; bool cpend = (l + 1 < DEPTH) && rep == 0;
    bool dry = false;
    for (int ndone = 0;; ++ndone) {
        if (cpend && (dry || ndone == cpos)) { pro::conv_share(p, l + 1, 1, lds); cpend = false; }
        if (dry) break;
        if (!claim_item(cnt, (unsigned)(SEQ / (8 * TPW)), misc, tid, q, chunk)) { dry = true; if (!cpend) break; continue; }

        const int tw = chunk * (8 * TPW) + wid * TPW;
#define TRR(dst, base, off) asm volatile("ds_read_b64_tr_b8 %0, %1 offset:%2" : "=&v"(dst) : "v"(base), "i"(off) : "memory")
#define EV4(w0, w1) __builtin_amdgcn_perm((w1), (w0), 0x06040200u)
#define OD4(w0, w1) __builtin_amdgcn_perm((w1), (w0), 0x07050301u)
#define G2_CQ(Q, AFQ) do { u32x2 ev[4], od[4]; \
                        TRR(ev[0], bnb[0], ((Q) >> 1) * 8192 + ((Q) & 1) * 4096); TRR(od[0], bnb[0], ((Q) >> 1) * 8192 + ((Q) & 1) * 4096 + 64); \
                        TRR(ev[1], bnb[1], ((Q) >> 1) * 8192 + ((Q) & 1) * 4096); TRR(od[1], bnb[1], ((Q) >> 1) * 8192 + ((Q) & 1) * 4096 + 64); \
                        TRR(ev[2], bnb[2], ((Q) >> 1) * 8192 + ((Q) & 1) * 4096); TRR(od[2], bnb[2], ((Q) >> 1) * 8192 + ((Q) & 1) * 4096 + 64); \
                        TRR(ev[3], bnb[3], ((Q) >> 1) * 8192 + ((Q) & 1) * 4096); TRR(od[3], bnb[3], ((Q) >> 1) * 8192 + ((Q) & 1) * 4096 + 64); \
                        asm volatile("s_waitcnt lgkmcnt(0)" ::: "memory"); __builtin_amdgcn_sched_barrier(0); \
                        _Pragma("unroll") for (int nb = 0; nb < 4; ++nb) { \
                            const long E = (long)(((unsigned long long)ev[nb].y << 32) | ev[nb].x), O = (long)(((unsigned long long)od[nb].y << 32) | od[nb].x); \
                            De[nb] = __builtin_amdgcn_mfma_f32_16x16x32_fp8_fp8((AFQ), E, De[nb], 0, 0, 0); Do[nb] = __builtin_amdgcn_mfma_f32_16x16x32_fp8_fp8((AFQ), O, Do[nb], 0, 0, 0); } } while (0)
#define G2_DMAQ(Q, EN) do { _Pragma("unroll") for (int nn = 0; nn < 4; ++nn) { const int n = ((Q) & 1) * 4 + nn; const int e = (EN)[(Q) * 4 + nn]; \
                        const unsigned char* src = vb + (unsigned)((unsigned)e * 128u + (unsigned)((j ^ fsw) * 16)); \
                        __builtin_amdgcn_global_load_lds((const unsigned*)src, (LAS unsigned*)(buf + ((Q) >> 1) * 8192 + n * 1024), 16, 0, 0); } } while (0)
#define G2_SMALLD(SLOT, TI) do { const int* ip_ = p.pidx + (size_t)(tw + (TI)) * 128 + lane; \
                        __builtin_amdgcn_global_load_lds((const unsigned*)ip_, (LAS unsigned*)(sm + (SLOT) * 768), 4, 0, 0); \
                        __builtin_amdgcn_global_load_lds((const unsigned*)(ip_ + 64), (LAS unsigned*)(sm + (SLOT) * 768 + 256), 4, 0, 0); \
                        __builtin_amdgcn_global_load_lds((const unsigned*)(as0 + (size_t)(TI) * 128), (LAS unsigned*)(sm + (SLOT) * 768 + 512), 4, 0, 0); } while (0)
#define G2_RDIX(SLOT, EN) do { _Pragma("unroll") for (int m = 0; m < 16; ++m) (EN)[m] = *(const LAS int*)(sm + (SLOT) * 768 + (m * 8 + rowi) * 4); } while (0)
#define G2_RDAF(SLOT, AF) do { _Pragma("unroll") for (int ks = 0; ks < 4; ++ks) (AF)[ks] = *(const LAS long*)(sm + (SLOT) * 768 + 512 + ks * 32 + c * 8); } while (0)
        {
            const int s = q;
            const unsigned char* vb = p.vS8 + ((size_t)(l * 16 + s) * PEER_N) * 128;
            const unsigned char* as0 = p.aB8 + (size_t)tw * 128 + (lane & 31) * 4;
            int en[16]; long af[4]; unsigned pend[4];
#pragma unroll
            for (int k = 0; k < 4; ++k) pend[k] = 0u;
            G2_SMALLD(0, 0); G2_SMALLD(1, 1);
            asm volatile("s_waitcnt vmcnt(0)" ::: "memory"); __builtin_amdgcn_sched_barrier(0);
            G2_RDIX(0, en);
            G2_DMAQ(0, en); G2_DMAQ(1, en); G2_DMAQ(2, en); G2_DMAQ(3, en);
            __builtin_amdgcn_sched_barrier(0);
            int sc = 0, sn = 1, s2 = 2;
#pragma unroll 1
            for (int i = 0; i < TPW; ++i) {
                const int t = tw + i;
                f32x4 De[4], Do[4];
#pragma unroll
                for (int nb = 0; nb < 4; ++nb) { De[nb] = (f32x4){0.f, 0.f, 0.f, 0.f}; Do[nb] = (f32x4){0.f, 0.f, 0.f, 0.f}; }
#pragma unroll
                for (int qq = 0; qq < 4; ++qq) {
                    if (qq == 0) vm_wait_le(12);
                    else if (i == TPW - 1) vm_wait_le(4 * (3 - qq) + 4);
                    else if (i >= 1 && i <= TPW - 3) vm_wait_le(19);
                    else vm_wait_le(15);
                    __builtin_amdgcn_sched_barrier(0);
                    if (qq == 0) {
                        G2_RDAF(sc, af);
                        if (i + 1 < TPW) G2_RDIX(sn, en);
                        if (i + 2 < TPW) G2_SMALLD(s2, i + 2);
                        if (i > 0 && c == 0) {
#pragma unroll
                            for (int nb = 0; nb < 4; ++nb) *(unsigned*)(podst + (size_t)(t - 1) * DM + s * 128 + nb * 32 + 2 * r) = pend[nb]; }
                        asm volatile("" ::: "memory"); __builtin_amdgcn_sched_barrier(0); }
                    G2_CQ(qq, af[qq]);
                    if (i + 1 < TPW) G2_DMAQ(qq, en);
                    __builtin_amdgcn_sched_barrier(0);
                }
#pragma unroll
                for (int nb = 0; nb < 4; ++nb) pend[nb] = cvtpk(De[nb][0] * (1.0f / (V_SCALE * A_SCALE)), Do[nb][0] * (1.0f / (V_SCALE * A_SCALE)));
                { const int tmp = sc; sc = sn; sn = s2; s2 = tmp; }
            }
            if (c == 0) {
#pragma unroll
                for (int nb = 0; nb < 4; ++nb) *(unsigned*)(podst + (size_t)(tw + TPW - 1) * DM + s * 128 + nb * 32 + 2 * r) = pend[nb]; }
        }
#undef G2_CQ
#undef G2_DMAQ
#undef G2_SMALLD
#undef G2_RDIX
#undef G2_RDAF
#undef EV4
#undef OD4
#undef TRR
    }
}
}

namespace pro {
__device__ __forceinline__ void tr_item(const float* W, int ldw, int K, bf16_t* WT, int nblk, int item, LAS float* scr, int lane) {
    const int kb = item / nblk, nb = item % nblk, k0 = 64 * kb, n0 = 32 * nb;
    const int kr = lane >> 3, nq = (lane & 7) * 4;
    f32x4 v[8];
#pragma unroll
    for (int i = 0; i < 8; ++i) v[i] = *(const f32x4*)(W + (size_t)(k0 + 8 * i + kr) * ldw + n0 + nq);
#pragma unroll
    for (int i = 0; i < 8; ++i) { LAS float* d = scr + (8 * i + kr) * 33 + nq; d[0] = v[i][0]; d[1] = v[i][1]; d[2] = v[i][2]; d[3] = v[i][3]; }
    asm volatile("s_waitcnt lgkmcnt(0)" ::: "memory");
    const int c = lane & 7;
#pragma unroll
    for (int j = 0; j < 4; ++j) { const int n = (lane >> 3) + 8 * j; const LAS float* s = scr + (8 * c) * 33 + n;
        u32x4 o; o.x = pk2(s[0 * 33], s[1 * 33]); o.y = pk2(s[2 * 33], s[3 * 33]); o.z = pk2(s[4 * 33], s[5 * 33]); o.w = pk2(s[6 * 33], s[7 * 33]);
        *(u32x4*)(WT + (size_t)(n0 + n) * K + k0 + 8 * c) = o; }
    asm volatile("s_waitcnt lgkmcnt(0)" ::: "memory");
}
__device__ __forceinline__ void tr_item2(const float* W, int ldw, int K, bf16_t* WT, int nblk2, int item, LAS float* scr, int lane) {
    const int kb = item / nblk2, nb = item % nblk2, k0 = 64 * kb, n0 = 64 * nb;
    const int kr = lane >> 3, nq = (lane & 7) * 4, c = lane & 7;
    f32x4 v[2][8];
#pragma unroll
    for (int h = 0; h < 2; ++h)
#pragma unroll
        for (int i = 0; i < 8; ++i) v[h][i] = *(const f32x4*)(W + (size_t)(k0 + 8 * i + kr) * ldw + n0 + 32 * h + nq);
#pragma unroll
    for (int h = 0; h < 2; ++h) {
#pragma unroll
        for (int i = 0; i < 8; ++i) { LAS float* d = scr + (8 * i + kr) * 33 + nq; d[0] = v[h][i][0]; d[1] = v[h][i][1]; d[2] = v[h][i][2]; d[3] = v[h][i][3]; }
        asm volatile("s_waitcnt lgkmcnt(0)" ::: "memory");
#pragma unroll
        for (int j = 0; j < 4; ++j) { const int n = (lane >> 3) + 8 * j; const LAS float* sp = scr + (8 * c) * 33 + n;
            u32x4 o; o.x = pk2(sp[0 * 33], sp[1 * 33]); o.y = pk2(sp[2 * 33], sp[3 * 33]); o.z = pk2(sp[4 * 33], sp[5 * 33]); o.w = pk2(sp[6 * 33], sp[7 * 33]);
            *(u32x4*)(WT + (size_t)(n0 + 32 * h + n) * K + k0 + 8 * c) = o; }
        asm volatile("s_waitcnt lgkmcnt(0)" ::: "memory");
    }
}
__device__ __forceinline__ void cvt_stream(const float* src, bf16_t* dst, size_t n8, size_t gtid, size_t ngt) {
    for (size_t i = gtid; i < n8; i += ngt) { const f32x4 a = ((const f32x4*)src)[2 * i], b = ((const f32x4*)src)[2 * i + 1];
        u32x4 o; o.x = pk2(a[0], a[1]); o.y = pk2(a[2], a[3]); o.z = pk2(b[0], b[1]); o.w = pk2(b[2], b[3]); ((u32x4*)dst)[i] = o; }
}
__device__ __forceinline__ void cvt_sliced(const float* src, bf16_t* dst, size_t gtid, size_t ngt) {
    for (size_t i = gtid; i < (size_t)DEPTH * PEER_N * DM / 8; i += ngt) { const f32x4 a = ((const f32x4*)src)[2 * i], b = ((const f32x4*)src)[2 * i + 1];
        const size_t k8 = i & 255, le = i >> 8, e = le & (PEER_N - 1), l = le >> 14;
        u32x4 o; o.x = pk2(a[0], a[1]); o.y = pk2(a[2], a[3]); o.z = pk2(b[0], b[1]); o.w = pk2(b[2], b[3]);
        *(u32x4*)(dst + (((l * 32 + (k8 >> 3)) * PEER_N + e) * 64 + (k8 & 7) * 8)) = o; }
}
__device__ __forceinline__ void cvt_sliced_fp8(const float* src, unsigned char* dst, float scale, size_t gtid, size_t ngt) {
    const size_t n4 = (size_t)DEPTH * PEER_N * DM / 4;
    for (size_t i0 = gtid; i0 < n4; i0 += 4 * ngt) {
        f32x4 v[4];
#pragma unroll
        for (int u = 0; u < 4; ++u) { const size_t i = i0 + u * ngt; if (i < n4) v[u] = ((const f32x4*)src)[i]; }
#pragma unroll
        for (int u = 0; u < 4; ++u) { const size_t i = i0 + u * ngt; if (i < n4) {
            const size_t k4 = i & 511, le = i >> 9, e = le & (PEER_N - 1), l = le >> 14;
            int w = __builtin_amdgcn_cvt_pk_fp8_f32(clamp8(v[u][0] * scale), clamp8(v[u][1] * scale), 0, false); w = __builtin_amdgcn_cvt_pk_fp8_f32(clamp8(v[u][2] * scale), clamp8(v[u][3] * scale), w, true);
            *(unsigned*)(dst + (((l * 16 + (k4 >> 5)) * PEER_N + e) * 128 + (k4 & 31) * 4)) = (unsigned)w; } }
    }
}
constexpr int I_MIX = 32 * 72, I_GATE = 32 * 128, I_BR = 8 * 32, I_SQ = 32 * 32, I_PW = 2 * 2;
constexpr int I_LAYER = I_MIX + I_GATE + 4 * I_BR + 2 * I_SQ + 4 * I_PW;
constexpr int CVT_CHUNKS = 4096;
constexpr int NTW = I_LAYER + 2 * CVT_CHUNKS;
constexpr int NWG_ITEMS = (NTW + 15) / 16;
template <bool VPERM>
__device__ __forceinline__ void cvt_chunk_fp8(const float* src, unsigned char* dst, float scale, size_t g0, int lane) {
    f32x4 v[2][8];
#pragma unroll
    for (int u = 0; u < 8; ++u) v[0][u] = ((const f32x4*)src)[g0 + u * 64 + lane];
#pragma unroll
    for (int b = 0; b < 4; ++b) {
        if (b + 1 < 4) {
#pragma unroll
            for (int u = 0; u < 8; ++u) v[(b + 1) & 1][u] = ((const f32x4*)src)[g0 + (b + 1) * 512 + u * 64 + lane]; }
#pragma unroll
        for (int u = 0; u < 8; ++u) { const size_t i = g0 + b * 512 + u * 64 + lane; const f32x4 x = v[b & 1][u];
            const size_t k4 = i & 511, le = i >> 9, e = le & (PEER_N - 1), l = le >> 14;
            int w = __builtin_amdgcn_cvt_pk_fp8_f32(clamp8(x[0] * scale), clamp8(x[1] * scale), 0, false); w = __builtin_amdgcn_cvt_pk_fp8_f32(clamp8(x[2] * scale), clamp8(x[3] * scale), w, true);
            if (VPERM) {
                const unsigned pw = (unsigned)__shfl_xor(w, 1); const bool oddl = (lane & 1) != 0;
                const unsigned o = oddl ? __builtin_amdgcn_perm((unsigned)w, pw, 0x07050301u) : __builtin_amdgcn_perm(pw, (unsigned)w, 0x06040200u);
                *(unsigned*)(dst + (((l * 16 + (k4 >> 5)) * PEER_N + e) * 128 + (oddl ? 64 : 0) + ((k4 & 31) >> 1) * 4)) = o; }
            else *(unsigned*)(dst + (((l * 16 + (k4 >> 5)) * PEER_N + e) * 128 + (k4 & 31) * 4)) = (unsigned)w; }
    }
}
__device__ __forceinline__ void conv_wave_item(const Params& p, int l, int w, LAS float* scr, int lane) {
    if (w >= NTW) return;
    if (w >= I_LAYER) { const int c = w - I_LAYER, tbl = c / CVT_CHUNKS, chunk = c % CVT_CHUNKS;
        const size_t g0 = (size_t)l * PEER_N * DM / 4 + (size_t)chunk * 2048;
        if (tbl == 0) cvt_chunk_fp8<false>(p.peer_u, p.uS8, U_SCALE, g0, lane); else cvt_chunk_fp8<true>(p.peer_v, p.vS8, V_SCALE, g0, lane);
        return; }
    int r = w;
    const float* win = p.w_in + (size_t)l * DM * INCOLS; bf16_t* wint = p.WinT + (size_t)l * NIN * DM;
    if (r < I_MIX) { tr_item2(win, INCOLS, DM, wint, 72, r, scr, lane); return; } r -= I_MIX;
    if (r < I_GATE) { tr_item2(win + NMIX + 4, INCOLS, DM, wint + (size_t)NMIX * DM, 128, r, scr, lane); return; } r -= I_GATE;
    if (r < 4 * I_BR) { const int n = r / I_BR; tr_item2(p.w_branch + ((size_t)l * 4 + n) * BWID * DM, DM, BWID, p.WbT + ((size_t)l * 4 + n) * DM * BWID, 32, r % I_BR, scr, lane); return; } r -= 4 * I_BR;
    if (r < I_SQ) { tr_item2(p.w_out + (size_t)l * DM * DM, DM, DM, p.WoT + (size_t)l * DM * DM, 32, r, scr, lane); return; } r -= I_SQ;
    if (r < I_SQ) { tr_item2(p.peer_wq + (size_t)l * DM * DM, DM, DM, p.WqT + (size_t)l * DM * DM, 32, r, scr, lane); return; } r -= I_SQ;
    { const int g = r / I_PW; tr_item2(p.pool_w + ((size_t)l * 4 + g) * 128 * 128, 128, 128, p.poolWT + ((size_t)l * 4 + g) * 128 * 128, 2, r % I_PW, scr, lane); }
}
__device__ __forceinline__ void conv_share(const Params& p, int L, int half, LAS unsigned char* lds) {
    const int tid = ltid(), wid = __builtin_amdgcn_readfirstlane(tid >> 6), lane = tid & 63;
    const int ngw = (int)gridDim.x * NWAVES, gw = lbid() * NWAVES + wid;
    LAS float* scr = (LAS float*)(lds + wid * 16384);
#pragma unroll 1
    for (int w = gw + half * ngw; w < NTW; w += 2 * ngw) conv_wave_item(p, L, w, scr, lane);
}
__device__ __forceinline__ void prologue(const Params& p, int vb, int nvb, LAS unsigned char* lds) {
    const int tid = ltid(), wid = __builtin_amdgcn_readfirstlane(tid >> 6), lane = tid & 63;
    const int gw = vb * NWAVES + wid, ngw = nvb * NWAVES;
    LAS float* scr = (LAS float*)(lds + wid * 16384);
    for (int w = gw; w < NTW; w += ngw) conv_wave_item(p, 0, w, scr, lane);
    const size_t gtid = (size_t)vb * NTHREADS + tid, ngt = (size_t)nvb * NTHREADS;
    cvt_stream(p.peer_keys, p.keysB, (size_t)DEPTH * 8 * 2 * 128 * 128 / 8, gtid, ngt);
    for (size_t i = gtid; i < (size_t)DEPTH * 4 * 128 * 128; i += ngt) { const int s = (int)(i & 127), t = (int)((i >> 7) & 127); p.sguW[i] = (bf16_t)(s <= t ? f2bf(p.sgu_w[i]) : 0u); }
    for (size_t i = gtid; i < (size_t)DEPTH * 4 * DM; i += ngt) { const int k = (int)(i % DM), g = (int)((i / DM) & 3), l = (int)(i / (4 * DM)); p.wfg[i] = p.w_in[((size_t)l * DM + k) * INCOLS + NMIX + g]; }
}
}

#define XB_CW_BAR   4096
#define XB_TMO      128
#define XB_XCNT(j)  (256  + 64 * (j))
#define XB_XSUB(j)  (1280 + 64 * (j))
#define XB_XGEN(j)  (2304 + 64 * (j))
#define XB_TOP      3328
#define XB_TOPGEN   3392
#define XCD_BAR_WORDS 3456
#define XB_SPIN_CAP (1u << 18)
__device__ __forceinline__ unsigned xb_ld(unsigned* p)              { return __hip_atomic_load(p, __ATOMIC_RELAXED, __HIP_MEMORY_SCOPE_AGENT); }
__device__ __forceinline__ unsigned xb_add(unsigned* p, unsigned v) { return __hip_atomic_fetch_add(p, v, __ATOMIC_RELAXED, __HIP_MEMORY_SCOPE_AGENT); }
#define XB_SPIN(cond, bar) do { unsigned _sp = 0; while (cond) { __builtin_amdgcn_s_sleep(1); \
    if ((++_sp & 255u) == 0u) { if (xb_ld(&(bar)[XB_TMO])) break; if (_sp > XB_SPIN_CAP) { atomicAdd(&(bar)[XB_TMO], 1u); break; } } } } while (0)
struct XcdBarrier { unsigned* bar; unsigned x; volatile LAS unsigned* st; };
__device__ __forceinline__ XcdBarrier xcd_barrier_post(unsigned* bar, volatile LAS unsigned* st) {
    XcdBarrier b; b.bar = bar; b.x = xb_xcc_id(); b.st = st;
    if (threadIdx.x == 0) (void)xb_add(&bar[XB_XCNT(b.x)], 1u);
    return b;
}
__device__ __forceinline__ void xcd_barrier_complete(unsigned* bar, unsigned x, unsigned& nloc, unsigned& nx) {
    const unsigned G = gridDim.x * gridDim.y * gridDim.z;
    unsigned sum, cnt, mine, sp = 0u;
    for (;;) {
        sum = 0u; cnt = 0u; mine = 0u;
#pragma unroll
        for (unsigned j = 0; j < 16; ++j) { const unsigned c = xb_ld(&bar[XB_XCNT(j)]); sum += c; cnt += (c > 0u) ? 1u : 0u; mine = (j == x) ? c : mine; }
        if (sum == G) break;
        __builtin_amdgcn_s_sleep(1);
        if ((++sp & 255u) == 0u) { if (xb_ld(&bar[XB_TMO])) break; if (sp > XB_SPIN_CAP) { atomicAdd(&bar[XB_TMO], 1u); break; } }
    }
    nloc = mine > 0u ? mine : 1u; nx = cnt > 0u ? cnt : 1u;
}
__device__ __forceinline__ void xcd_barrier(const XcdBarrier& b) {
    asm volatile("s_waitcnt vmcnt(0)" ::: "memory");
    __syncthreads();
    if (threadIdx.x == 0) {
        const unsigned long long wsv = ((const LAS unsigned long long*)((LAS unsigned char*)b.st - LDS_BARW + LDS_PTAB))[19];
        const unsigned wlo = __builtin_amdgcn_readfirstlane((unsigned)wsv), whi = __builtin_amdgcn_readfirstlane((unsigned)(wsv >> 32));
        unsigned* bar = (unsigned*)(GAS unsigned*)((((unsigned long long)whi << 32) | wlo) + WS_CTL + (size_t)XB_CW_BAR * 4);
        __builtin_amdgcn_s_waitcnt(0);
        unsigned nloc = b.st[0], nx = b.st[1];
        if (nloc == 0u) { xcd_barrier_complete(bar, b.x, nloc, nx); b.st[0] = nloc; b.st[1] = nx; }
        const unsigned old = xb_add(&bar[XB_XSUB(b.x)], 1u);
        const unsigned gen = old / nloc;
        if (old + 1u == (gen + 1u) * nloc) {
            __builtin_amdgcn_fence(__ATOMIC_RELEASE, "agent");
            asm volatile("s_waitcnt vmcnt(0)" ::: "memory");
            const unsigned og = xb_add(&bar[XB_TOP], 1u);
            const unsigned tg = og / nx;
            if (og + 1u == (tg + 1u) * nx) xb_add(&bar[XB_TOPGEN], 1u);
            else XB_SPIN(xb_ld(&bar[XB_TOPGEN]) == tg, bar);
            __builtin_amdgcn_fence(__ATOMIC_ACQUIRE, "agent");
            xb_add(&bar[XB_XGEN(b.x)], 1u);
            asm volatile("s_waitcnt vmcnt(0)" ::: "memory");
        } else {
            XB_SPIN(xb_ld(&bar[XB_XGEN(b.x)]) == gen, bar);
            __builtin_amdgcn_fence(__ATOMIC_ACQUIRE, "agent");
            asm volatile("s_waitcnt vmcnt(0)" ::: "memory");
        }
    }
    __syncthreads();
}

constexpr int NPH_LAYER = 9, NPHASES = 2 + DEPTH * NPH_LAYER;
constexpr int CW_BAR = XB_CW_BAR;


template <class T> __device__ __forceinline__ T* ldptr(const LAS unsigned long long* ptab, int i) {
    const unsigned long long v = ptab[i];
    const unsigned lo = __builtin_amdgcn_readfirstlane((unsigned)v), hi = __builtin_amdgcn_readfirstlane((unsigned)(v >> 32));
    return (T*)(GAS T*)(((unsigned long long)hi << 32) | lo);
}
__device__ __forceinline__ Params mkparams(const LAS unsigned long long* ptab) {
    Params p;
    p.x = ldptr<const float>(ptab, 0); p.norm1_g = ldptr<const float>(ptab, 1); p.w_in = ldptr<const float>(ptab, 2); p.conv_w = ldptr<const float>(ptab, 3);
    p.sgu_norm_g = ldptr<const float>(ptab, 4); p.sgu_w = ldptr<const float>(ptab, 5); p.sgu_b = ldptr<const float>(ptab, 6); p.pool_w = ldptr<const float>(ptab, 7);
    p.pool_scale = ldptr<const float>(ptab, 8); p.forget_b = ldptr<const float>(ptab, 9); p.w_branch = ldptr<const float>(ptab, 10); p.w_out = ldptr<const float>(ptab, 11);
    p.norm2_g = ldptr<const float>(ptab, 12); p.peer_wq = ldptr<const float>(ptab, 13); p.peer_keys = ldptr<const float>(ptab, 14); p.peer_u = ldptr<const float>(ptab, 15);
    p.peer_v = ldptr<const float>(ptab, 16); p.final_g = ldptr<const float>(ptab, 17); p.out = ldptr<float>(ptab, 18);
    unsigned char* ws = ldptr<unsigned char>(ptab, 19);
    p.WinT = (bf16_t*)(ws + WS_WIN); p.WbT = (bf16_t*)(ws + WS_WB); p.WoT = (bf16_t*)(ws + WS_WO); p.WqT = (bf16_t*)(ws + WS_WQ); p.keysB = (bf16_t*)(ws + WS_KEYS);
    p.uS = (bf16_t*)(ws + WS_U); p.vS = (bf16_t*)(ws + WS_V); p.sguW = (bf16_t*)(ws + WS_SGUW); p.poolWT = (bf16_t*)(ws + WS_POOLW);
    p.wfg = (float*)(ws + WS_WFG); p.h = (float*)(ws + WS_H); p.macc = (float*)(ws + WS_MACC); p.flog = (float*)(ws + WS_FLOG); p.F = (float*)(ws + WS_F); p.pgate = (float*)(ws + WS_PGATE);
    p.xn = (bf16_t*)(ws + WS_XN); p.zmix = (bf16_t*)(ws + WS_ZMIX); p.zgate = (unsigned char*)(ws + WS_ZGATE); p.po = (bf16_t*)(ws + WS_MACC); p.br = (bf16_t*)(ws + WS_BR); p.merged = (bf16_t*)(ws + WS_MERGED); p.q = (bf16_t*)(ws + WS_Q);
    p.pidx = (int*)(ws + WS_PIDX); p.ctl = (unsigned*)(ws + WS_CTL); p.pq = (float*)(ws + WS_PQ); p.aB = (bf16_t*)(ws + WS_AB); p.uS8 = (unsigned char*)(ws + WS_U); p.vS8 = (unsigned char*)(ws + WS_V); p.hn8 = (unsigned char*)(ws + WS_HN8); p.aB8 = (unsigned char*)(ws + WS_AB); p.ssqp = (float*)(ws + WS_SSQP); p.rs2 = (float*)(ws + WS_RS2);
    return p;
}

__global__ void __launch_bounds__(NTHREADS, 2) mega(Args a) {
    extern __shared__ __attribute__((aligned(16))) unsigned char lds_raw[];
    LAS unsigned char* lds = (LAS unsigned char*)lds_raw;
    const int tid = threadIdx.x;
    LAS unsigned long long* ptab = (LAS unsigned long long*)(lds + LDS_PTAB);
    if (tid == 0) {
#pragma unroll
        for (int i = 0; i < 18; ++i) ptab[i] = (unsigned long long)a.in[i];
        ptab[18] = (unsigned long long)a.out; ptab[19] = (unsigned long long)a.ws;
    }
    const int G = gridDim.x;
    const int lo = a.ph_lo, hi = a.ph_hi;
    volatile LAS unsigned* barw = (volatile LAS unsigned*)(lds + LDS_BARW);
    if (tid == 0) { barw[0] = 0u; barw[1] = 0u; barw[2] = 0u; barw[3] = 0u; }
    __syncthreads();
    XcdBarrier bar; bar.bar = (unsigned*)(a.ws + WS_CTL) + CW_BAR; bar.x = 0; bar.st = barw;
    if (hi - lo > 1) bar = xcd_barrier_post((unsigned*)(a.ws + WS_CTL) + CW_BAR, barw);
#define PP const Params p = mkparams(ptab); const int tid_ = ltid(), vb = lbid(), wid = __builtin_amdgcn_readfirstlane(tid_ >> 6), lane = tid_ & 63, gw = vb * NWAVES + wid, ngw = G * NWAVES; (void)lane; (void)gw; (void)ngw
#ifndef KMASK
#define KMASK 0xFFFF
#endif
#define KON(b) (((KMASK) >> (b)) & 1)
#ifndef REPEAT_KIND
#define REPEAT_KIND -1
#endif
#define REPS(k) (((REPEAT_KIND) == (k) || ((k) == 3 && ((REPEAT_KIND) >= 13 && (REPEAT_KIND) <= 17))) ? 2 : 1)
#define REPLOOP(k) for (int rep = 0; rep < REPS(k); ++rep, (rep < REPS(k) ? xcd_barrier(bar) : (void)0))
#define IN(k) (lo <= (k) && (k) < hi)
#define SEAM(k) do { if (IN(k) && IN((k) + 1)) xcd_barrier(bar); } while (0)

    if (KON(0) && IN(0)) REPLOOP(0) { PP; pro::prologue(p, vb, G, lds); }
    SEAM(0);
#pragma unroll 1
    for (int l = 0; l < DEPTH; ++l) {
        const int base = 1 + NPH_LAYER * l;
        if (KON(1) && IN(base + 0)) REPLOOP(1) { PP; norm_phase<true>(p, l, l == 0 ? p.x : p.h, l == 0 ? (const bf16_t*)nullptr : p.po, p.norm1_g + (size_t)l * DM, gw, ngw, lane); }
        SEAM(base + 0);
        if (KON(2) && IN(base + 1)) REPLOOP(2) { PP;
            if (vb >= G - 4) cumsum_head(p, vb - (G - 4), lds);
            pg8::Gemm g{p.xn, p.WinT + (size_t)l * NIN * DM, SEQ, NIN, DM, DM, DM}; pg8::StaticOrder S; S.init(SEQ, NIN, G, vb);
            if (G == 256) S.imax = 6;
            pg8::EpiInproj E{p.zmix, p.zgate, p.ctl + CW_KN + l * 16};
            pg8::gemm_phase<pg8::EpiInproj, pg8::StaticOrder>(lds, g, S, E);
        }
        SEAM(base + 1);
        if (IN(base + 2)) REPLOOP(3) { PP;
            volatile LAS unsigned* misc = (volatile LAS unsigned*)(lds + LDS_MISC);
            unsigned* head = p.ctl + CW_MIXQ + (l * 2 + rep) * 64;
            for (;;) {
                __syncthreads();
                if (tid_ == 0) misc[0] = __hip_atomic_fetch_add(head, 1u, __ATOMIC_RELAXED, __HIP_MEMORY_SCOPE_AGENT);
                __syncthreads();
                int it = (int)misc[0];
                const int nleft = (G == 256) ? 64 : 0;
                if (it >= nleft + 128 + 192) break;
                if (it < nleft) { if (KON(2) && rep == 0) {
                    pg8::Gemm g{p.xn, p.WinT + (size_t)l * NIN * DM, SEQ, NIN, DM, DM, DM}; pg8::StaticOrder S; S.init(SEQ, NIN, G, it); S.i0 = 6; S.imax = 7;
                    pg8::EpiInproj E{p.zmix, p.zgate, p.ctl + CW_KN + l * 16};
                    pg8::gemm_phase<pg8::EpiInproj, pg8::StaticOrder>(lds, g, S, E); }
                    continue; }
                it -= nleft;
                if (it < 128) { if (KON(3) && (rep == 0 || (REPEAT_KIND) != 14)) { const int qb = 31 - (it >> 2), g = it & 3;
                    fa::attn_unit(p.zmix, p.F + (size_t)g * SEQ, p.br, g, qb, (__uint_as_float(__hip_atomic_load(p.ctl + CW_KN + l * 16 + g * 4 + 0, __ATOMIC_RELAXED, __HIP_MEMORY_SCOPE_AGENT)) + __uint_as_float(__hip_atomic_load(p.ctl + CW_KN + l * 16 + g * 4 + 1, __ATOMIC_RELAXED, __HIP_MEMORY_SCOPE_AGENT)) + __uint_as_float(__hip_atomic_load(p.ctl + CW_KN + l * 16 + g * 4 + 2, __ATOMIC_RELAXED, __HIP_MEMORY_SCOPE_AGENT)) + __uint_as_float(__hip_atomic_load(p.ctl + CW_KN + l * 16 + g * 4 + 3, __ATOMIC_RELAXED, __HIP_MEMORY_SCOPE_AGENT))), (LAS char*)lds); } }
                else if (KON(4) && (rep == 0 || (REPEAT_KIND) != 13)) { const int k = it - 128, t0 = (k & 63) * 128;
                    if (k < 64) { if (rep == 0 || (REPEAT_KIND) == 14 || (REPEAT_KIND) == 15) mix::sgu_item(p, l, t0, lds); }
                    else if (k < 128) { if (rep == 0 || (REPEAT_KIND) == 14 || (REPEAT_KIND) == 16) mix::pool_item(p, l, t0, lds); }
                    else { if (rep == 0 || (REPEAT_KIND) == 14 || (REPEAT_KIND) == 17) mix::conv_item(p, l, t0); } }
            }
            __syncthreads();
        }
        SEAM(base + 2);
        if (KON(5) && IN(base + 3)) REPLOOP(5) { PP;
            pg8::Gemm g{p.br, p.WbT + (size_t)l * 4 * DM * BWID, SEQ, DM, BWID, DM, BWID}; pg8::MergeOrder S; S.so.init(SEQ, DM, G, vb);
            pg8::EpiMerge E{p.zgate, p.merged};
            pg8::gemm_phase<pg8::EpiMerge, pg8::MergeOrder>(lds, g, S, E);
        }
        SEAM(base + 3);
        if (KON(6) && IN(base + 4)) { PP;
            pg8::Gemm g{p.merged, p.WoT + (size_t)l * DM * DM, SEQ, DM, DM, DM, DM}; pg8::StaticOrder S; S.init(SEQ, DM, G, vb);
            pg8::EpiResNorm E{l == 0 ? p.x : p.h, l == 0 ? (const bf16_t*)nullptr : p.po, p.h, p.norm2_g + (size_t)l * DM, p.xn, p.hn8, p.ssqp};
            pg8::gemm_phase<pg8::EpiResNorm, pg8::StaticOrder>(lds, g, S, E);
        }
        SEAM(base + 4);
        if (KON(8) && IN(base + 5)) REPLOOP(8) { PP;
            pg8::Gemm g{p.xn, p.WqT + (size_t)l * DM * DM, SEQ, DM, DM, DM, DM}; pg8::StaticOrder S; S.init(SEQ, DM, G, vb);
            pg8::Unit u0; int tab_pm = -1;
            LAS float* rstab = (LAS float*)(lds + LDS_RSTAB);
            if (S.next(0, u0)) { tab_pm = u0.pm; const int rr = tid_ >> 1, hf = tid_ & 1, r = u0.pm * 256 + rr;
                const f32x4* pp = (const f32x4*)(p.ssqp + (size_t)r * 32 + hf * 16); float sm = 0.f;
#pragma unroll
                for (int k = 0; k < 4; ++k) { const f32x4 v = pp[k]; sm += v[0]; sm += v[1]; sm += v[2]; sm += v[3]; }
                const float so = __shfl_xor(sm, 1); const float tot = hf ? (so + sm) : (sm + so);
                const float rs = __builtin_amdgcn_rsqf(tot * (1.f / DM) + EPS);
                if (hf == 0) { rstab[rr] = rs; if (u0.pn == 0) p.rs2[r] = rs; } }
            __syncthreads();
            pg8::EpiScaleBf16 E{p.q, DM, p.ssqp, rstab, tab_pm};
            pg8::gemm_phase<pg8::EpiScaleBf16, pg8::StaticOrder>(lds, g, S, E);
            pg8::Unit u;
            for (int ui = 0; S.next(ui, u); ++ui) { __syncthreads(); peer::topk_item(p, l, u.pm * 256, u.pn, lds); peer::topk_item(p, l, u.pm * 256 + 128, u.pn, lds); }
            __syncthreads();
        }
        SEAM(base + 5);
        if (KON(10) && IN(base + 6)) REPLOOP(10) { PP; peer::gather1_phase(p, l, lds, rep); }
        SEAM(base + 6);
        if (KON(10) && IN(base + 7)) REPLOOP(12) { PP; peer::gather_reduce_phase(p, p.rs2, (size_t)vb * NTHREADS + tid_, (size_t)G * NTHREADS); }
        SEAM(base + 7);
        if (KON(10) && IN(base + 8)) REPLOOP(11) { PP; peer::gather2_phase(p, l, lds, rep); }
        SEAM(base + 8);
    }
    if (KON(11) && IN(NPHASES - 1)) { PP; final_norm_phase(p, gw, ngw, lane); }
#undef IN
#undef SEAM
}

extern "C" void kernel_launch(void* const* d_in, const int* in_sizes, int n_in, void* d_out, int out_size, void* d_ws, size_t ws_size, hipStream_t stream) {
    static int grid = 0;
    if (grid == 0) {
        if (n_in != 18 || out_size != SEQ * DM || ws_size < WS_END) { fprintf(stderr, "kernel_launch: unexpected shapes (n_in %d, out %d, ws %zu < %zu)\n", n_in, out_size, ws_size, (size_t)WS_END); grid = -1; return; }
        int dev = 0, cus = 0;
        if (hipGetDevice(&dev) != hipSuccess || hipDeviceGetAttribute(&cus, hipDeviceAttributeMultiprocessorCount, dev) != hipSuccess) { grid = -1; return; }
        if (hipFuncSetAttribute((const void*)mega, hipFuncAttributeMaxDynamicSharedMemorySize, LDS_BYTES) != hipSuccess) { fprintf(stderr, "kernel_launch: hipFuncSetAttribute failed\n"); grid = -1; return; }
        int per_cu = 0;
        if (hipOccupancyMaxActiveBlocksPerMultiprocessor(&per_cu, (const void*)mega, NTHREADS, LDS_BYTES) != hipSuccess || per_cu < 1) fprintf(stderr, "kernel_launch: occupancy query reports %d\n", per_cu);
        (void)hipGetLastError();
        grid = cus;
    }
    if (grid < 0) return;
    unsigned char* ws = (unsigned char*)d_ws;
    (void)hipMemsetAsync(ws + WS_CTL, 0, CTL_BYTES, stream);
    Args a{};
    for (int i = 0; i < 18; ++i) a.in[i] = (const float*)d_in[i];
    a.out = (float*)d_out; a.ws = ws;
#if N_LAUNCH_MODE == 1
    a.ph_lo = 0; a.ph_hi = NPHASES;
    hipLaunchKernelGGL(mega, dim3(grid), dim3(NTHREADS), LDS_BYTES, stream, a);
#else
    for (int ph = 0; ph < NPHASES; ++ph) { a.ph_lo = ph; a.ph_hi = ph + 1; hipLaunchKernelGGL(mega, dim3(grid), dim3(NTHREADS), LDS_BYTES, stream, a); }
#endif
}
```

Baseline: 4.370 ms.

## Run gate and PEER query projections in FP8 with scaled MFMA

Adds an FP8 path to the shared GEMM routine that uses the 16x16x128 f8f6f4 scaled MFMA. The gate columns of the input projection and the PEER query projection now read FP8 activations and FP8 weights, which are pre-scaled during the weight transpose, and the epilogues divide the scale back out. This halves operand bandwidth and MFMA issue for those GEMMs, and the input projection is split into a bf16 mixer part and an FP8 gate part. The PEER gather kernels also move to the wider scaled MFMA and switch to a static work split at 256 blocks, and the bf16 xn write in the residual epilogue is dropped. The cost is lower precision on gates and queries, plus possible range issues from the fixed scales.

After: 3.808 ms. 12.9% less time.

```diff
diff --git a/kernel.hip b/kernel.hip
--- a/kernel.hip
+++ b/kernel.hip
@@ -13,6 +13,8 @@
 typedef unsigned u32x2 __attribute__((ext_vector_type(2)));
 typedef unsigned u32x4 __attribute__((ext_vector_type(4)));
 typedef long i64x2 __attribute__((ext_vector_type(2)));
+typedef int i32x4 __attribute__((ext_vector_type(4)));
+typedef int i32x8 __attribute__((ext_vector_type(8)));
 
 #ifndef N_LAUNCH_MODE
 #define N_LAUNCH_MODE 1
@@ -23,6 +25,8 @@
 constexpr int PEER_N = 16384;
 constexpr float A_SCALE = 64.f;
 constexpr float V_SCALE = 16.f;
+constexpr float W8_SCALE = 64.f;
+constexpr float X8_SCALE = 8.f;
 constexpr float U_SCALE = 64.f;
 constexpr int C_A = 0, C_B = 1536, C_C = 2560, C_Q = 3072, C_K = 3584, C_V = 4096;
 constexpr float EPS = 1e-6f;
@@ -134,10 +138,11 @@
     __host__ __device__ __forceinline__ bool next(int i, Unit& u) const { if (!so.next(i >> 2, u)) return false; const int n = i & 3; u.aco = n * BWID; u.bro = n * DM; return true; }
 };
 
-template <class Epi, class Sched>
+template <class Epi, class Sched, bool F8 = false>
 __device__ __forceinline__ void gemm_phase(LAS unsigned char* lds, const Gemm g, const Sched& S, const Epi& E) {
     const int tid = ltid(), wid = __builtin_amdgcn_readfirstlane(tid >> 6), lane = tid & 63, wr = wid >> 2, wc = wid & 3, fr = lane & 15, fq = lane >> 4;
     const int K = g.K, nt = K / BK;
+    const int sc1_ = 0x7f7f7f7f; (void)sc1_;
     unsigned voffA[2], voffB[2];
 #pragma unroll
     for (int i = 0; i < 2; ++i) { int R, C; stage_rc(tid * 16 + i * 8192, R, C); const int Rb = Epi::PERM ? ((R & ~31) + perm32(R & 31)) : R;
@@ -154,8 +159,12 @@
         __builtin_amdgcn_global_load_lds((const unsigned*)((const char*)(gbase) + (voff)[_i]), (LAS unsigned*)(lds + (bufoff) + ldsw + _i * 8192), 16, 0, 0); } while (0)
 #define PG8_LDA(dst, b, h) do { _Pragma("unroll") for (int m = 0; m < 4; ++m) _Pragma("unroll") for (int k = 0; k < 2; ++k) dst[m][k] = *(const LAS bf16x8*)(lds + PG8_SA(b, h) + aoff + m * 2048 + k * 1024); } while (0)
 #define PG8_LDB(dst, b, h) do { _Pragma("unroll") for (int n = 0; n < 2; ++n) _Pragma("unroll") for (int k = 0; k < 2; ++k) dst[n][k] = *(const LAS bf16x8*)(lds + PG8_SB(b, h) + boff + n * 2048 + k * 1024); } while (0)
-#define PG8_MMA(ai, bj, At, Bt) do { __builtin_amdgcn_s_setprio(1); _Pragma("unroll") for (int m = 0; m < 4; ++m) _Pragma("unroll") for (int n = 0; n < 2; ++n) _Pragma("unroll") for (int k = 0; k < 2; ++k) \
-        acc[ai][bj][m][n] = __builtin_amdgcn_mfma_f32_16x16x32_bf16(Bt[n][k], At[m][k], acc[ai][bj][m][n], 0, 0, 0); __builtin_amdgcn_s_setprio(0); } while (0)
+#define PG8_V8(x) __builtin_shufflevector(__builtin_bit_cast(i32x4, (x)[0]), __builtin_bit_cast(i32x4, (x)[1]), 0, 1, 2, 3, 4, 5, 6, 7)
+#define PG8_MMA(ai, bj, At, Bt) do { __builtin_amdgcn_s_setprio(1); _Pragma("unroll") for (int m = 0; m < 4; ++m) _Pragma("unroll") for (int n = 0; n < 2; ++n) { \
+        if constexpr (F8) { const i32x8 b8_ = PG8_V8(Bt[n]), a8_ = PG8_V8(At[m]);     \
+            asm volatile("v_mfma_scale_f32_16x16x128_f8f6f4 %0, %1, %2, %0, %3, %3 op_sel_hi:[0,0,0]" : "+v"(acc[ai][bj][m][n]) : "v"(b8_), "v"(a8_), "v"(sc1_)); } \
+        else { _Pragma("unroll") for (int k = 0; k < 2; ++k) acc[ai][bj][m][n] = __builtin_amdgcn_mfma_f32_16x16x32_bf16(Bt[n][k], At[m][k], acc[ai][bj][m][n], 0, 0, 0); } } \
+        __builtin_amdgcn_s_setprio(0); } while (0)
 #define PG8_WAIT_V(n) asm volatile("s_waitcnt vmcnt(" #n ")" ::: "memory")
 #define PG8_WAIT_L(n) asm volatile("s_waitcnt lgkmcnt(" #n ")" ::: "memory")
 #define PG8_BAR __builtin_amdgcn_s_barrier()
@@ -196,6 +205,7 @@
             PG8_WAIT_V(8); PG8_WAIT_L(0); PG8_BAR; PG8_MMA(1, 0, At, B0); PG8_MMA(1, 1, At, B1); PG8_BAR; PG8_SCHED;
         }
         if (wr == 0) PG8_BAR;
+        if constexpr (F8) asm volatile("s_nop 15\n\ts_nop 15" ::: "memory");
         bool keep = false;
         if constexpr (Epi::HORNER) keep = E.scale(acc, cur, wr, wc, fr, fq); else E(acc, cur, wr, wc, fr, fq);
         if (!has_next) break;
@@ -222,6 +232,7 @@
 #undef PG8_LDA
 #undef PG8_LDB
 #undef PG8_MMA
+#undef PG8_V8
 #undef PG8_WAIT_V
 #undef PG8_WAIT_L
 #undef PG8_BAR
@@ -231,9 +242,11 @@
 __device__ __forceinline__ size_t gate_off(int row, int gcol) { return ((size_t)(row >> 4) * (NGATE / 32) + (size_t)(gcol >> 5)) * 512 + (size_t)((row & 15) * 32 + (gcol & 31)); }
 struct EpiInproj {
     static constexpr bool PERM = true; static constexpr bool HORNER = false;
+    int pn0; float zs;
     bf16_t* zmix; unsigned char* zgate; unsigned* kn;
     __device__ __forceinline__ void operator()(const f32x4 (&acc)[2][2][4][2], const Unit& u, int wr, int wc, int fr, int fq) const {
-        if (u.pn == C_K / BM || u.pn == C_K / BM + 1) {
+        const int pnt = u.pn + pn0;
+        if (pnt == C_K / BM || pnt == C_K / BM + 1) {
 #pragma unroll
             for (int bj = 0; bj < 2; ++bj) { float mx = 0.f;
 #pragma unroll
@@ -244,9 +257,9 @@
                         q2 += __shfl_xor(q2, 16); q2 += __shfl_xor(q2, 32); mx = fmaxf(mx, q2); }
 #pragma unroll
                 for (int o = 1; o < 16; o <<= 1) mx = fmaxf(mx, __shfl_xor(mx, o));
-                if ((threadIdx.x & 63) == 0) atomicMax(kn + ((u.pn - C_K / BM) * 2 + bj) * 4 + wc, __float_as_uint(mx)); }
-        }
-        const int row0 = u.pm * BM + wr * 64 + fr; int colt = u.pn * BM; const bool gate = colt >= NMIX;
+                if ((threadIdx.x & 63) == 0) atomicMax(kn + ((pnt - C_K / BM) * 2 + bj) * 4 + wc, __float_as_uint(mx)); }
+        }
+        const int row0 = u.pm * BM + wr * 64 + fr; int colt = pnt * BM; const bool gate = colt >= NMIX;
         if (gate) {
             const int col0 = colt - NMIX + wc * 32 + 8 * fq;
 #pragma unroll
@@ -256,8 +269,8 @@
 #pragma unroll
                     for (int bj = 0; bj < 2; ++bj) { const f32x4 v0 = acc[ai][bj][m][0], v1 = acc[ai][bj][m][1]; unsigned w0 = 0u, w1 = 0u;
 #pragma unroll
-                        for (int e = 0; e < 4; ++e) { w0 = __builtin_amdgcn_cvt_pk_u8_f32(__builtin_truncf(sigmoid_f(v0[e]) * 255.f + 0.5f), e, w0);
-                                                      w1 = __builtin_amdgcn_cvt_pk_u8_f32(__builtin_truncf(sigmoid_f(v1[e]) * 255.f + 0.5f), e, w1); }
+                        for (int e = 0; e < 4; ++e) { w0 = __builtin_amdgcn_cvt_pk_u8_f32(__builtin_truncf(sigmoid_f(v0[e] * zs) * 255.f + 0.5f), e, w0);
+                                                      w1 = __builtin_amdgcn_cvt_pk_u8_f32(__builtin_truncf(sigmoid_f(v1[e] * zs) * 255.f + 0.5f), e, w1); }
                         *(u32x2*)(zgate + gate_off(grow, col0 + bj * HALF)) = (u32x2){w0, w1}; } }
             return;
         }
@@ -346,8 +359,6 @@
                         f32x4* hp = (f32x4*)(h + off); hp[0] = v0; hp[1] = v1;
                         q2 += (v0[0] * v0[0] + v0[1] * v0[1]) + (v0[2] * v0[2] + v0[3] * v0[3]) + (v1[0] * v1[0] + v1[1] * v1[1]) + (v1[2] * v1[2] + v1[3] * v1[3]);
                         const f32x4 y0 = v0 * gv[bj][0], y1 = v1 * gv[bj][1];
-                        u32x4 w; w.x = cvtpk(y0[0], y0[1]); w.y = cvtpk(y0[2], y0[3]); w.z = cvtpk(y1[0], y1[1]); w.w = cvtpk(y1[2], y1[3]);
-                        *(u32x4*)(xn + off) = w;
                         int f0 = __builtin_amdgcn_cvt_pk_fp8_f32(clamp8(y0[0]), clamp8(y0[1]), 0, false); f0 = __builtin_amdgcn_cvt_pk_fp8_f32(clamp8(y0[2]), clamp8(y0[3]), f0, true);
                         int f1 = __builtin_amdgcn_cvt_pk_fp8_f32(clamp8(y1[0]), clamp8(y1[1]), 0, false); f1 = __builtin_amdgcn_cvt_pk_fp8_f32(clamp8(y1[2]), clamp8(y1[3]), f1, true);
                         *(u32x2*)(hn8 + off) = (u32x2){(unsigned)f0, (unsigned)f1}; }
@@ -364,14 +375,14 @@
 }
 struct EpiScaleBf16 {
     static constexpr bool PERM = true; static constexpr bool HORNER = false;
-    bf16_t* O; int ldc; const float* part; const LAS float* rstab; int tab_pm;
+    bf16_t* O; int ldc; const float* part; const LAS float* rstab; int tab_pm; float osc;
     __device__ __forceinline__ void operator()(const f32x4 (&acc)[2][2][4][2], const Unit& u, int wr, int wc, int fr, int fq) const {
         const int row0 = u.pm * BM + wr * 64 + fr; const int col0 = u.pn * BM + wc * 32 + 8 * fq;
 #pragma unroll
         for (int ai = 0; ai < 2; ++ai)
 #pragma unroll
             for (int m = 0; m < 4; ++m) { const int r = row0 + ai * HALF + m * 16; bf16_t* rowp = O + (size_t)r * ldc + col0;
-                const float rs = (u.pm == tab_pm) ? rstab[r - u.pm * BM] : row_rs(part, r);
+                const float rs = ((u.pm == tab_pm) ? rstab[r - u.pm * BM] : row_rs(part, r)) * osc;
 #pragma unroll
                 for (int bj = 0; bj < 2; ++bj) { const f32x4 v0 = acc[ai][bj][m][0] * rs, v1 = acc[ai][bj][m][1] * rs;
                     u32x4 w; w.x = cvtpk(v0[0], v0[1]); w.y = cvtpk(v0[2], v0[3]); w.z = cvtpk(v1[0], v1[1]); w.w = cvtpk(v1[2], v1[3]);
@@ -756,6 +767,8 @@
         for (int j = 0; j < 8; ++j) { const f32x4 y = v[j] * rstd * gv[j];
             u32x2 w; w.x = pk2(y[0], y[1]); w.y = pk2(y[2], y[3]); o8[64 * j] = w;
             if (!FORGET) { int f8 = __builtin_amdgcn_cvt_pk_fp8_f32(clamp8(y[0]), clamp8(y[1]), 0, false); f8 = __builtin_amdgcn_cvt_pk_fp8_f32(clamp8(y[2]), clamp8(y[3]), f8, true);
+                ((unsigned*)(p.hn8 + (size_t)t * DM))[lane + 64 * j] = (unsigned)f8; }
+            if (FORGET) { int f8 = __builtin_amdgcn_cvt_pk_fp8_f32(clamp8(y[0] * X8_SCALE), clamp8(y[1] * X8_SCALE), 0, false); f8 = __builtin_amdgcn_cvt_pk_fp8_f32(clamp8(y[2] * X8_SCALE), clamp8(y[3] * X8_SCALE), f8, true);
                 ((unsigned*)(p.hn8 + (size_t)t * DM))[lane + 64 * j] = (unsigned)f8; }
             if (FORGET) {
 #pragma unroll
@@ -964,12 +977,16 @@
     for (int g = 0; g < 8; ++g) mk[g] = ((r >> 1) == g) ? 1.f : 0.f;
     const bool odd = (r & 1) != 0;
     int q, chunk;
-    const int cpos = (lbid() >> 3) % 5; bool cpend = (l + 1 < DEPTH) && rep == 0;
-    bool dry = false;
+    const int cpos = (lbid() & 1) * 4; bool cpend = (l + 1 < DEPTH) && rep == 0;
+    bool dry = false; const bool sdeal = (gridDim.x == 256u); int sit = 0;
     for (int ndone = 0;; ++ndone) {
         if (cpend && (dry || ndone == cpos)) { pro::conv_share(p, l + 1, 0, lds); cpend = false; }
         if (dry) break;
-        if (!claim_item(cnt, (unsigned)(SEQ / (8 * TPW)), misc, tid, q, chunk)) { dry = true; if (!cpend) break; continue; }
+        bool got;
+        if (sdeal) { got = sit < 4;
+            if (got) { q = (lbid() & 7) * 2 + (sit >> 1); chunk = (lbid() >> 3) * 2 + (sit & 1); ++sit; } }
+        else got = claim_item(cnt, (unsigned)(SEQ / (8 * TPW)), misc, tid, q, chunk);
+        if (!got) { dry = true; if (!cpend) break; continue; }
 
         const int tw = chunk * (8 * TPW) + wid * TPW;
         float acc[TPW][2];
@@ -978,14 +995,13 @@
 #define G1_DMAQ(Q, EN) do { _Pragma("unroll") for (int nn = 0; nn < 4; ++nn) { const int n = ((Q) & 1) * 4 + nn; const int e = (EN)[(Q) * 4 + nn]; \
                         const unsigned char* src = ub + (unsigned)((unsigned)e * 128u + (unsigned)((j ^ ((n & 1) * 4 + fw)) * 16)); \
                         __builtin_amdgcn_global_load_lds((const unsigned*)src, (LAS unsigned*)(buf + ((Q) >> 1) * 8192 + n * 1024), 16, 0, 0); } } while (0)
+#define G1_V8(x0, x1) __builtin_shufflevector(__builtin_bit_cast(i32x4, (x0)), __builtin_bit_cast(i32x4, (x1)), 0, 1, 2, 3, 4, 5, 6, 7)
 #define G1_CQ(Q, H0, H1, I) do { const int gga = ((Q) & 1) * 2, ga = ((Q) >> 1) * 4 + gga;     \
                         const i64x2 A0a = *(const LAS i64x2*)(uintptr_t)(bk0 + ((Q) >> 1) * 8192 + gga * 2048), A1a = *(const LAS i64x2*)(uintptr_t)(bk1 + ((Q) >> 1) * 8192 + gga * 2048); \
                         const i64x2 A0b = *(const LAS i64x2*)(uintptr_t)(bk0 + ((Q) >> 1) * 8192 + gga * 2048 + 2048), A1b = *(const LAS i64x2*)(uintptr_t)(bk1 + ((Q) >> 1) * 8192 + gga * 2048 + 2048); \
-                        f32x4 Ca = __builtin_amdgcn_mfma_f32_16x16x32_fp8_fp8(A0a[0], (H0)[0], (f32x4){0.f, 0.f, 0.f, 0.f}, 0, 0, 0); \
-                        f32x4 Cb = __builtin_amdgcn_mfma_f32_16x16x32_fp8_fp8(A0b[0], (H0)[0], (f32x4){0.f, 0.f, 0.f, 0.f}, 0, 0, 0); \
-                        Ca = __builtin_amdgcn_mfma_f32_16x16x32_fp8_fp8(A0a[1], (H0)[1], Ca, 0, 0, 0); Cb = __builtin_amdgcn_mfma_f32_16x16x32_fp8_fp8(A0b[1], (H0)[1], Cb, 0, 0, 0); \
-                        Ca = __builtin_amdgcn_mfma_f32_16x16x32_fp8_fp8(A1a[0], (H1)[0], Ca, 0, 0, 0); Cb = __builtin_amdgcn_mfma_f32_16x16x32_fp8_fp8(A1b[0], (H1)[0], Cb, 0, 0, 0); \
-                        Ca = __builtin_amdgcn_mfma_f32_16x16x32_fp8_fp8(A1a[1], (H1)[1], Ca, 0, 0, 0); Cb = __builtin_amdgcn_mfma_f32_16x16x32_fp8_fp8(A1b[1], (H1)[1], Cb, 0, 0, 0); \
+                        const i32x8 hv_ = G1_V8(H0, H1); \
+                        const f32x4 Ca = __builtin_amdgcn_mfma_scale_f32_16x16x128_f8f6f4(G1_V8(A0a, A1a), hv_, (f32x4){0.f, 0.f, 0.f, 0.f}, 0, 0, 0, 0x7f7f7f7f, 0, 0x7f7f7f7f); \
+                        const f32x4 Cb = __builtin_amdgcn_mfma_scale_f32_16x16x128_f8f6f4(G1_V8(A0b, A1b), hv_, (f32x4){0.f, 0.f, 0.f, 0.f}, 0, 0, 0, 0x7f7f7f7f, 0, 0x7f7f7f7f); \
                         acc[I][0] = fmaf(mk[ga], odd ? Ca[2] : Ca[0], acc[I][0]); acc[I][1] = fmaf(mk[ga], odd ? Ca[3] : Ca[1], acc[I][1]); \
                         acc[I][0] = fmaf(mk[ga + 1], odd ? Cb[2] : Cb[0], acc[I][0]); acc[I][1] = fmaf(mk[ga + 1], odd ? Cb[3] : Cb[1], acc[I][1]); \
                         asm volatile("s_waitcnt lgkmcnt(0)" ::: "memory"); } while (0)
@@ -1027,6 +1043,7 @@
 #undef G1_RDHY
 #undef G1_DMAQ
 #undef G1_CQ
+#undef G1_V8
         const int j0 = 16 * (r >> 1) + 4 * c + 2 * (r & 1);
 #pragma unroll
         for (int i = 0; i < TPW; ++i) *(unsigned*)((bf16_t*)p.pq + ((size_t)q * SEQ + tw + i) * 128 + j0) = cvtpk(acc[i][0], acc[i][1]);
@@ -1059,26 +1076,28 @@
 #pragma unroll
     for (int nb = 0; nb < 4; ++nb) bnb[nb] = (int)(uintptr_t)buf + (c * 8 + tr_r) * 128 + ((nb ^ ((tr_r >> 1) & 3)) * 16) + tr_h * 8;
     int q, chunk;
-    const int cpos = (lbid() >> 3) % 5; bool cpend = (l + 1 < DEPTH) && rep == 0;
-    bool dry = false;
+    const int cpos = (lbid() & 1) * 4; bool cpend = (l + 1 < DEPTH) && rep == 0;
+    bool dry = false; const bool sdeal = (gridDim.x == 256u); int sit = 0;
     for (int ndone = 0;; ++ndone) {
         if (cpend && (dry || ndone == cpos)) { pro::conv_share(p, l + 1, 1, lds); cpend = false; }
         if (dry) break;
-        if (!claim_item(cnt, (unsigned)(SEQ / (8 * TPW)), misc, tid, q, chunk)) { dry = true; if (!cpend) break; continue; }
+        bool got;
+        if (sdeal) { got = sit < 4;
+            if (got) { q = (lbid() & 7) * 2 + (sit >> 1); chunk = (lbid() >> 3) * 2 + (sit & 1); ++sit; } }
+        else got = claim_item(cnt, (unsigned)(SEQ / (8 * TPW)), misc, tid, q, chunk);
+        if (!got) { dry = true; if (!cpend) break; continue; }
 
         const int tw = chunk * (8 * TPW) + wid * TPW;
 #define TRR(dst, base, off) asm volatile("ds_read_b64_tr_b8 %0, %1 offset:%2" : "=&v"(dst) : "v"(base), "i"(off) : "memory")
 #define EV4(w0, w1) __builtin_amdgcn_perm((w1), (w0), 0x06040200u)
 #define OD4(w0, w1) __builtin_amdgcn_perm((w1), (w0), 0x07050301u)
-#define G2_CQ(Q, AFQ) do { u32x2 ev[4], od[4]; \
-                        TRR(ev[0], bnb[0], ((Q) >> 1) * 8192 + ((Q) & 1) * 4096); TRR(od[0], bnb[0], ((Q) >> 1) * 8192 + ((Q) & 1) * 4096 + 64); \
-                        TRR(ev[1], bnb[1], ((Q) >> 1) * 8192 + ((Q) & 1) * 4096); TRR(od[1], bnb[1], ((Q) >> 1) * 8192 + ((Q) & 1) * 4096 + 64); \
-                        TRR(ev[2], bnb[2], ((Q) >> 1) * 8192 + ((Q) & 1) * 4096); TRR(od[2], bnb[2], ((Q) >> 1) * 8192 + ((Q) & 1) * 4096 + 64); \
-                        TRR(ev[3], bnb[3], ((Q) >> 1) * 8192 + ((Q) & 1) * 4096); TRR(od[3], bnb[3], ((Q) >> 1) * 8192 + ((Q) & 1) * 4096 + 64); \
-                        asm volatile("s_waitcnt lgkmcnt(0)" ::: "memory"); __builtin_amdgcn_sched_barrier(0); \
-                        _Pragma("unroll") for (int nb = 0; nb < 4; ++nb) { \
-                            const long E = (long)(((unsigned long long)ev[nb].y << 32) | ev[nb].x), O = (long)(((unsigned long long)od[nb].y << 32) | od[nb].x); \
-                            De[nb] = __builtin_amdgcn_mfma_f32_16x16x32_fp8_fp8((AFQ), E, De[nb], 0, 0, 0); Do[nb] = __builtin_amdgcn_mfma_f32_16x16x32_fp8_fp8((AFQ), O, Do[nb], 0, 0, 0); } } while (0)
+#define G2_CQ(Q) do {   \
+                        TRR(evq[Q][0], bnb[0], ((Q) >> 1) * 8192 + ((Q) & 1) * 4096); TRR(odq[Q][0], bnb[0], ((Q) >> 1) * 8192 + ((Q) & 1) * 4096 + 64); \
+                        TRR(evq[Q][1], bnb[1], ((Q) >> 1) * 8192 + ((Q) & 1) * 4096); TRR(odq[Q][1], bnb[1], ((Q) >> 1) * 8192 + ((Q) & 1) * 4096 + 64); \
+                        TRR(evq[Q][2], bnb[2], ((Q) >> 1) * 8192 + ((Q) & 1) * 4096); TRR(odq[Q][2], bnb[2], ((Q) >> 1) * 8192 + ((Q) & 1) * 4096 + 64); \
+                        TRR(evq[Q][3], bnb[3], ((Q) >> 1) * 8192 + ((Q) & 1) * 4096); TRR(odq[Q][3], bnb[3], ((Q) >> 1) * 8192 + ((Q) & 1) * 4096 + 64); \
+                        asm volatile("s_waitcnt lgkmcnt(0)" ::: "memory"); __builtin_amdgcn_sched_barrier(0); } while (0)
+#define G2_V8(x0, x1, x2, x3) ((i32x8){(int)(x0).x, (int)(x0).y, (int)(x1).x, (int)(x1).y, (int)(x2).x, (int)(x2).y, (int)(x3).x, (int)(x3).y})
 #define G2_DMAQ(Q, EN) do { _Pragma("unroll") for (int nn = 0; nn < 4; ++nn) { const int n = ((Q) & 1) * 4 + nn; const int e = (EN)[(Q) * 4 + nn]; \
                         const unsigned char* src = vb + (unsigned)((unsigned)e * 128u + (unsigned)((j ^ fsw) * 16)); \
                         __builtin_amdgcn_global_load_lds((const unsigned*)src, (LAS unsigned*)(buf + ((Q) >> 1) * 8192 + n * 1024), 16, 0, 0); } } while (0)
@@ -1104,9 +1123,7 @@
 #pragma unroll 1
             for (int i = 0; i < TPW; ++i) {
                 const int t = tw + i;
-                f32x4 De[4], Do[4];
-#pragma unroll
-                for (int nb = 0; nb < 4; ++nb) { De[nb] = (f32x4){0.f, 0.f, 0.f, 0.f}; Do[nb] = (f32x4){0.f, 0.f, 0.f, 0.f}; }
+                u32x2 evq[4][4], odq[4][4];
 #pragma unroll
                 for (int qq = 0; qq < 4; ++qq) {
                     if (qq == 0) vm_wait_le(12);
@@ -1122,12 +1139,18 @@
 #pragma unroll
                             for (int nb = 0; nb < 4; ++nb) *(unsigned*)(podst + (size_t)(t - 1) * DM + s * 128 + nb * 32 + 2 * r) = pend[nb]; }
                         asm volatile("" ::: "memory"); __builtin_amdgcn_sched_barrier(0); }
-                    G2_CQ(qq, af[qq]);
+                    G2_CQ(qq);
                     if (i + 1 < TPW) G2_DMAQ(qq, en);
                     __builtin_amdgcn_sched_barrier(0);
                 }
-#pragma unroll
-                for (int nb = 0; nb < 4; ++nb) pend[nb] = cvtpk(De[nb][0] * (1.0f / (V_SCALE * A_SCALE)), Do[nb][0] * (1.0f / (V_SCALE * A_SCALE)));
+                {
+                    const u32x2 a0 = __builtin_bit_cast(u32x2, af[0]), a1 = __builtin_bit_cast(u32x2, af[1]), a2 = __builtin_bit_cast(u32x2, af[2]), a3 = __builtin_bit_cast(u32x2, af[3]);
+                    const i32x8 a8 = G2_V8(a0, a1, a2, a3);
+#pragma unroll
+                    for (int nb = 0; nb < 4; ++nb) {
+                        const f32x4 De = __builtin_amdgcn_mfma_scale_f32_16x16x128_f8f6f4(a8, G2_V8(evq[0][nb], evq[1][nb], evq[2][nb], evq[3][nb]), (f32x4){0.f, 0.f, 0.f, 0.f}, 0, 0, 0, 0x7f7f7f7f, 0, 0x7f7f7f7f);
+                        const f32x4 Do = __builtin_amdgcn_mfma_scale_f32_16x16x128_f8f6f4(a8, G2_V8(odq[0][nb], odq[1][nb], odq[2][nb], odq[3][nb]), (f32x4){0.f, 0.f, 0.f, 0.f}, 0, 0, 0, 0x7f7f7f7f, 0, 0x7f7f7f7f);
+                        pend[nb] = cvtpk(De[0] * (1.0f / (V_SCALE * A_SCALE)), Do[0] * (1.0f / (V_SCALE * A_SCALE))); } }
                 { const int tmp = sc; sc = sn; sn = s2; s2 = tmp; }
             }
             if (c == 0) {
@@ -1135,6 +1158,7 @@
                 for (int nb = 0; nb < 4; ++nb) *(unsigned*)(podst + (size_t)(tw + TPW - 1) * DM + s * 128 + nb * 32 + 2 * r) = pend[nb]; }
         }
 #undef G2_CQ
+#undef G2_V8
 #undef G2_DMAQ
 #undef G2_SMALLD
 #undef G2_RDIX
@@ -1163,6 +1187,7 @@
         *(u32x4*)(WT + (size_t)(n0 + n) * K + k0 + 8 * c) = o; }
     asm volatile("s_waitcnt lgkmcnt(0)" ::: "memory");
 }
+template <bool F8OUT = false>
 __device__ __forceinline__ void tr_item2(const float* W, int ldw, int K, bf16_t* WT, int nblk2, int item, LAS float* scr, int lane) {
     const int kb = item / nblk2, nb = item % nblk2, k0 = 64 * kb, n0 = 64 * nb;
     const int kr = lane >> 3, nq = (lane & 7) * 4, c = lane & 7;
@@ -1178,8 +1203,11 @@
         asm volatile("s_waitcnt lgkmcnt(0)" ::: "memory");
 #pragma unroll
         for (int j = 0; j < 4; ++j) { const int n = (lane >> 3) + 8 * j; const LAS float* sp = scr + (8 * c) * 33 + n;
-            u32x4 o; o.x = pk2(sp[0 * 33], sp[1 * 33]); o.y = pk2(sp[2 * 33], sp[3 * 33]); o.z = pk2(sp[4 * 33], sp[5 * 33]); o.w = pk2(sp[6 * 33], sp[7 * 33]);
-            *(u32x4*)(WT + (size_t)(n0 + 32 * h + n) * K + k0 + 8 * c) = o; }
+            if (F8OUT) { int w0 = __builtin_amdgcn_cvt_pk_fp8_f32(clamp8(sp[0 * 33] * W8_SCALE), clamp8(sp[1 * 33] * W8_SCALE), 0, false); w0 = __builtin_amdgcn_cvt_pk_fp8_f32(clamp8(sp[2 * 33] * W8_SCALE), clamp8(sp[3 * 33] * W8_SCALE), w0, true);
+                int w1 = __builtin_amdgcn_cvt_pk_fp8_f32(clamp8(sp[4 * 33] * W8_SCALE), clamp8(sp[5 * 33] * W8_SCALE), 0, false); w1 = __builtin_amdgcn_cvt_pk_fp8_f32(clamp8(sp[6 * 33] * W8_SCALE), clamp8(sp[7 * 33] * W8_SCALE), w1, true);
+                *(u32x2*)((unsigned char*)WT + (size_t)(n0 + 32 * h + n) * K + k0 + 8 * c) = (u32x2){(unsigned)w0, (unsigned)w1}; }
+            else { u32x4 o; o.x = pk2(sp[0 * 33], sp[1 * 33]); o.y = pk2(sp[2 * 33], sp[3 * 33]); o.z = pk2(sp[4 * 33], sp[5 * 33]); o.w = pk2(sp[6 * 33], sp[7 * 33]);
+                *(u32x4*)(WT + (size_t)(n0 + 32 * h + n) * K + k0 + 8 * c) = o; } }
         asm volatile("s_waitcnt lgkmcnt(0)" ::: "memory");
     }
 }
@@ -1241,10 +1269,10 @@
     int r = w;
     const float* win = p.w_in + (size_t)l * DM * INCOLS; bf16_t* wint = p.WinT + (size_t)l * NIN * DM;
     if (r < I_MIX) { tr_item2(win, INCOLS, DM, wint, 72, r, scr, lane); return; } r -= I_MIX;
-    if (r < I_GATE) { tr_item2(win + NMIX + 4, INCOLS, DM, wint + (size_t)NMIX * DM, 128, r, scr, lane); return; } r -= I_GATE;
+    if (r < I_GATE) { tr_item2<true>(win + NMIX + 4, INCOLS, DM, wint + (size_t)NMIX * DM, 128, r, scr, lane); return; } r -= I_GATE;
     if (r < 4 * I_BR) { const int n = r / I_BR; tr_item2(p.w_branch + ((size_t)l * 4 + n) * BWID * DM, DM, BWID, p.WbT + ((size_t)l * 4 + n) * DM * BWID, 32, r % I_BR, scr, lane); return; } r -= 4 * I_BR;
     if (r < I_SQ) { tr_item2(p.w_out + (size_t)l * DM * DM, DM, DM, p.WoT + (size_t)l * DM * DM, 32, r, scr, lane); return; } r -= I_SQ;
-    if (r < I_SQ) { tr_item2(p.peer_wq + (size_t)l * DM * DM, DM, DM, p.WqT + (size_t)l * DM * DM, 32, r, scr, lane); return; } r -= I_SQ;
+    if (r < I_SQ) { tr_item2<true>(p.peer_wq + (size_t)l * DM * DM, DM, DM, p.WqT + (size_t)l * DM * DM, 32, r, scr, lane); return; } r -= I_SQ;
     { const int g = r / I_PW; tr_item2(p.pool_w + ((size_t)l * 4 + g) * 128 * 128, 128, 128, p.poolWT + ((size_t)l * 4 + g) * 128 * 128, 2, r % I_PW, scr, lane); }
 }
 __device__ __forceinline__ void conv_share(const Params& p, int L, int half, LAS unsigned char* lds) {
@@ -1258,7 +1286,10 @@
     const int tid = ltid(), wid = __builtin_amdgcn_readfirstlane(tid >> 6), lane = tid & 63;
     const int gw = vb * NWAVES + wid, ngw = nvb * NWAVES;
     LAS float* scr = (LAS float*)(lds + wid * 16384);
-    for (int w = gw; w < NTW; w += ngw) conv_wave_item(p, 0, w, scr, lane);
+    {
+        const int kmax = (NTW + ngw - 1) / ngw;
+        for (int k = 0; k < kmax; ++k) { const int w = gw + ((vb & 1) ? (kmax - 1 - k) : k) * ngw; if (w < NTW) conv_wave_item(p, 0, w, scr, lane); }
+    }
     const size_t gtid = (size_t)vb * NTHREADS + tid, ngt = (size_t)nvb * NTHREADS;
     cvt_stream(p.peer_keys, p.keysB, (size_t)DEPTH * 8 * 2 * 128 * 128 / 8, gtid, ngt);
     for (size_t i = gtid; i < (size_t)DEPTH * 4 * 128 * 128; i += ngt) { const int s = (int)(i & 127), t = (int)((i >> 7) & 127); p.sguW[i] = (bf16_t)(s <= t ? f2bf(p.sgu_w[i]) : 0u); }
@@ -1392,11 +1423,16 @@
         if (KON(1) && IN(base + 0)) REPLOOP(1) { PP; norm_phase<true>(p, l, l == 0 ? p.x : p.h, l == 0 ? (const bf16_t*)nullptr : p.po, p.norm1_g + (size_t)l * DM, gw, ngw, lane); }
         SEAM(base + 0);
         if (KON(2) && IN(base + 1)) REPLOOP(2) { PP;
-            if (vb >= G - 4) cumsum_head(p, vb - (G - 4), lds);
-            pg8::Gemm g{p.xn, p.WinT + (size_t)l * NIN * DM, SEQ, NIN, DM, DM, DM}; pg8::StaticOrder S; S.init(SEQ, NIN, G, vb);
-            if (G == 256) S.imax = 6;
-            pg8::EpiInproj E{p.zmix, p.zgate, p.ctl + CW_KN + l * 16};
-            pg8::gemm_phase<pg8::EpiInproj, pg8::StaticOrder>(lds, g, S, E);
+            if (vb < 4) cumsum_head(p, vb, lds);
+            {
+                pg8::Gemm g{p.xn, p.WinT + (size_t)l * NIN * DM, SEQ, NMIX, DM, DM, DM}; pg8::StaticOrder S; S.init(SEQ, NMIX, G, vb);
+                pg8::EpiInproj E{0, 1.f, p.zmix, p.zgate, p.ctl + CW_KN + l * 16};
+                pg8::gemm_phase<pg8::EpiInproj, pg8::StaticOrder>(lds, g, S, E); }
+            {
+                pg8::Gemm g8{(const bf16_t*)p.hn8, p.WinT + (size_t)l * NIN * DM + (size_t)NMIX * DM, SEQ, NGATE, DM / 2, DM / 2, DM / 2}; pg8::StaticOrder S; S.init(SEQ, NGATE, G, vb);
+                if (G == 256 && vb < 64) S.imax = 2;
+                pg8::EpiInproj E{NMIX / 256, 1.0f / (X8_SCALE * W8_SCALE), p.zmix, p.zgate, p.ctl + CW_KN + l * 16};
+                pg8::gemm_phase<pg8::EpiInproj, pg8::StaticOrder, true>(lds, g8, S, E); }
         }
         SEAM(base + 1);
         if (IN(base + 2)) REPLOOP(3) { PP;
@@ -1407,12 +1443,12 @@
                 if (tid_ == 0) misc[0] = __hip_atomic_fetch_add(head, 1u, __ATOMIC_RELAXED, __HIP_MEMORY_SCOPE_AGENT);
                 __syncthreads();
                 int it = (int)misc[0];
-                const int nleft = (G == 256) ? 64 : 0;
+                const int nleft = (G == 256) ? 128 : 0;
                 if (it >= nleft + 128 + 192) break;
                 if (it < nleft) { if (KON(2) && rep == 0) {
-                    pg8::Gemm g{p.xn, p.WinT + (size_t)l * NIN * DM, SEQ, NIN, DM, DM, DM}; pg8::StaticOrder S; S.init(SEQ, NIN, G, it); S.i0 = 6; S.imax = 7;
-                    pg8::EpiInproj E{p.zmix, p.zgate, p.ctl + CW_KN + l * 16};
-                    pg8::gemm_phase<pg8::EpiInproj, pg8::StaticOrder>(lds, g, S, E); }
+                    pg8::Gemm g8{(const bf16_t*)p.hn8, p.WinT + (size_t)l * NIN * DM + (size_t)NMIX * DM, SEQ, NGATE, DM / 2, DM / 2, DM / 2}; pg8::StaticOrder S; S.init(SEQ, NGATE, G, it & 63); S.i0 = 2 + (it >> 6); S.imax = S.i0 + 1;
+                    pg8::EpiInproj E{NMIX / 256, 1.0f / (X8_SCALE * W8_SCALE), p.zmix, p.zgate, p.ctl + CW_KN + l * 16};
+                    pg8::gemm_phase<pg8::EpiInproj, pg8::StaticOrder, true>(lds, g8, S, E); }
                     continue; }
                 it -= nleft;
                 if (it < 128) { if (KON(3) && (rep == 0 || (REPEAT_KIND) != 14)) { const int qb = 31 - (it >> 2), g = it & 3;
@@ -1438,7 +1474,7 @@
         }
         SEAM(base + 4);
         if (KON(8) && IN(base + 5)) REPLOOP(8) { PP;
-            pg8::Gemm g{p.xn, p.WqT + (size_t)l * DM * DM, SEQ, DM, DM, DM, DM}; pg8::StaticOrder S; S.init(SEQ, DM, G, vb);
+            pg8::Gemm g{(const bf16_t*)p.hn8, p.WqT + (size_t)l * DM * DM, SEQ, DM, DM / 2, DM / 2, DM / 2}; pg8::StaticOrder S; S.init(SEQ, DM, G, vb);
             pg8::Unit u0; int tab_pm = -1;
             LAS float* rstab = (LAS float*)(lds + LDS_RSTAB);
             if (S.next(0, u0)) { tab_pm = u0.pm; const int rr = tid_ >> 1, hf = tid_ & 1, r = u0.pm * 256 + rr;
@@ -1449,8 +1485,8 @@
                 const float rs = __builtin_amdgcn_rsqf(tot * (1.f / DM) + EPS);
                 if (hf == 0) { rstab[rr] = rs; if (u0.pn == 0) p.rs2[r] = rs; } }
             __syncthreads();
-            pg8::EpiScaleBf16 E{p.q, DM, p.ssqp, rstab, tab_pm};
-            pg8::gemm_phase<pg8::EpiScaleBf16, pg8::StaticOrder>(lds, g, S, E);
+            pg8::EpiScaleBf16 E{p.q, DM, p.ssqp, rstab, tab_pm, 1.0f / W8_SCALE};
+            pg8::gemm_phase<pg8::EpiScaleBf16, pg8::StaticOrder, true>(lds, g, S, E);
             pg8::Unit u;
             for (int ui = 0; S.next(ui, u); ++ui) { __syncthreads(); peer::topk_item(p, l, u.pm * 256, u.pn, lds); peer::topk_item(p, l, u.pm * 256 + 128, u.pn, lds); }
             __syncthreads();
```
